# Kernel tuning notes

Hardware: AMD Instinct MI355X
Metric: run time of the kernel (lower is better)

Reference implementation:

```python
"""One inference step (1 trunk layer) of a hybrid autoregressive decoder, for a prompt group and a sample group that share the same weights.

Layer: x += W_merge( g_A*conv_branch + g_B*ssd_branch + g_C*mem_attn_branch ),  x += SwiGLU(RMSNorm(x)); final RMSNorm.
All three token mixers read the same RMSNorm(x) through ONE combined input projection w_in whose columns are
partitioned as [sc_B | sc_C | sc_x | ssm_z | ssm_xBC | ssm_dt | attn_q | gates(3*D_MODEL)].
  A: short gated convolution  y = W_out( B * conv3( C * x_in ) ), depthwise causal width-3 conv.
  B: Mamba-2 SSD, 32 heads x 64, state 128, 4 B/C groups, causal depthwise conv (width 4) on x/B/C, SiLU gate, grouped RMSNorm;
     chunked scan (chunk 128) for the prompt, per-token recurrence for the sample (mathematically identical).
  C: cross-attention (4 heads x 256) into 256 memory tokens, keys/values from RMSNorm(mem).

Inputs:
  x_prompt (BATCH, SEQ, D_MODEL), x_sample (DEC_BATCH, DEC_SEQ, D_MODEL), mem_prompt (BATCH, MEM_LEN, D_MODEL)
  cache_mem_k, cache_mem_v   (DEPTH, DEC_BATCH, MEM_LEN, ATTN_HEADS, ATTN_HEAD_DIM)
  state_conv                 (DEPTH, DEC_BATCH, SC_WIDTH-1, SC_DIM)
  state_ssm_conv             (DEPTH, DEC_BATCH, SSM_CONV-1, SSM_CONV_DIM)
  state_ssm                  (DEPTH, DEC_BATCH, SSM_HEADS, SSM_HEAD_DIM, SSM_STATE)
  followed by the layer weights.
Output tuple:
  (y_prompt (BATCH, SEQ, D_MODEL), y_sample (DEC_BATCH, DEC_SEQ, D_MODEL),
   prompt_mem_k, prompt_mem_v (DEPTH, BATCH, MEM_LEN, ATTN_HEADS, ATTN_HEAD_DIM),
   prompt_conv (DEPTH, BATCH, SC_WIDTH-1, SC_DIM), prompt_ssm_conv (DEPTH, BATCH, SSM_CONV-1, SSM_CONV_DIM),
   prompt_ssm (DEPTH, BATCH, SSM_HEADS, SSM_HEAD_DIM, SSM_STATE),
   sample_conv (DEPTH, DEC_BATCH, SC_WIDTH-1, SC_DIM), sample_ssm_conv (DEPTH, DEC_BATCH, SSM_CONV-1, SSM_CONV_DIM),
   sample_ssm (DEPTH, DEC_BATCH, SSM_HEADS, SSM_HEAD_DIM, SSM_STATE))
"""
import math
import jax, jax.numpy as jnp
from jax import lax
import numpy as np

D_MODEL = 1024
BATCH = 8
SEQ = 2048
DEPTH = 1
DEC_BATCH = 128
DEC_SEQ = 1

RMS_EPS = 1e-6
SC_DIM = D_MODEL
SC_WIDTH = 3
SSM_D_INNER = 2 * D_MODEL
SSM_HEAD_DIM = 64
SSM_HEADS = SSM_D_INNER // SSM_HEAD_DIM
SSM_STATE = 128
SSM_GROUPS = 4
SSM_CONV = 4
SSM_CHUNK = 128
SSM_CONV_DIM = SSM_D_INNER + 2 * SSM_GROUPS * SSM_STATE
MEM_LEN = 256
ATTN_HEADS = 4
ATTN_HEAD_DIM = D_MODEL // ATTN_HEADS
ATTN_DIM = ATTN_HEADS * ATTN_HEAD_DIM
N_BRANCHES = 3
FFN_HIDDEN = ((8 * D_MODEL // 3 + 255) // 256) * 256
IN_SIZES = (SC_DIM, SC_DIM, SC_DIM, SSM_D_INNER, SSM_CONV_DIM, SSM_HEADS, ATTN_DIM, N_BRANCHES * D_MODEL)
IN_COLS = sum(IN_SIZES)


def rmsnorm(x, w, eps=RMS_EPS):
    xf = x.astype(jnp.float32)
    y = xf * lax.rsqrt(jnp.mean(xf * xf, axis=-1, keepdims=True) + eps)
    return (y * w.astype(jnp.float32)).astype(x.dtype)


def group_rmsnorm(x, w, groups, eps=RMS_EPS):
    xf = x.astype(jnp.float32)
    shp = xf.shape
    xg = xf.reshape(shp[:-1] + (groups, shp[-1] // groups))
    xg = xg * lax.rsqrt(jnp.mean(xg * xg, axis=-1, keepdims=True) + eps)
    return (xg.reshape(shp) * w.astype(jnp.float32)).astype(x.dtype)


def causal_depthwise_conv(u, hist, w):
    width = w.shape[0]
    seq = u.shape[1]
    full = jnp.concatenate([hist.astype(u.dtype), u], axis=1)
    out = full[:, 0:seq] * w[0]
    for k in range(1, width):
        out = out + full[:, k:k + seq] * w[k]
    return out, full[:, seq:]


def ssd_chunked(xs, dt, a, bm, cm, s0):
    bsz, seq, nh, hd = xs.shape
    ng, ns = bm.shape[2], bm.shape[3]
    hpg = nh // ng
    q = SSM_CHUNK
    nc = seq // q
    f32 = jnp.float32
    xdt = (xs.astype(f32) * dt[..., None]).reshape(bsz, nc, q, ng, hpg, hd)
    br = bm.astype(f32).reshape(bsz, nc, q, ng, ns)
    cr = cm.astype(f32).reshape(bsz, nc, q, ng, ns)
    acum = jnp.cumsum((dt * a).reshape(bsz, nc, q, ng, hpg), axis=2)
    causal = jnp.tril(jnp.ones((q, q), dtype=bool))[:, :, None, None]
    seg = acum[:, :, :, None] - acum[:, :, None, :]
    lmat = jnp.exp(jnp.where(causal, seg, -jnp.inf))
    cb = jnp.einsum('bcign,bcjgn->bcijg', cr, br)
    y_diag = jnp.einsum('bcijg,bcijgh,bcjghp->bcighp', cb, lmat, xdt)
    decay_states = jnp.exp(acum[:, :, -1:] - acum)
    chunk_states = jnp.einsum('bcjgn,bcjgh,bcjghp->bcghpn', br, decay_states, xdt)
    chunk_decay = jnp.exp(acum[:, :, -1])

    def carry_step(s, inp):
        st, dec = inp
        return s * dec[..., None, None] + st, s

    s_init = s0.astype(f32).reshape(bsz, ng, hpg, hd, ns)
    s_final, s_prev = lax.scan(carry_step, s_init,
                               (jnp.moveaxis(chunk_states, 1, 0), jnp.moveaxis(chunk_decay, 1, 0)))
    s_prev = jnp.moveaxis(s_prev, 0, 1)
    y_off = jnp.einsum('bcign,bcghpn,bcigh->bcighp', cr, s_prev, jnp.exp(acum))
    y = (y_diag + y_off).reshape(bsz, seq, nh, hd)
    return y.astype(xs.dtype), s_final.reshape(bsz, nh, hd, ns).astype(s0.dtype)


def ssd_recurrent(xs, dt, a, bm, cm, s0):
    hpg = xs.shape[2] // bm.shape[2]
    f32 = jnp.float32

    def step(s, inp):
        xt, dtt, bt, ct = inp
        bh = jnp.repeat(bt, hpg, axis=1)
        ch = jnp.repeat(ct, hpg, axis=1)
        s = s * jnp.exp(dtt * a)[..., None, None] + (dtt[..., None] * xt)[..., None] * bh[:, :, None, :]
        return s, jnp.einsum('bhpn,bhn->bhp', s, ch)

    seqs = (jnp.moveaxis(xs.astype(f32), 1, 0), jnp.moveaxis(dt.astype(f32), 1, 0),
            jnp.moveaxis(bm.astype(f32), 1, 0), jnp.moveaxis(cm.astype(f32), 1, 0))
    s_final, ys = lax.scan(step, s0.astype(f32), seqs)
    return jnp.moveaxis(ys, 0, 1).astype(xs.dtype), s_final.astype(s0.dtype)


def mixer_block(xn, mem_k, mem_v, sc_hist, ssm_hist, ssm_s0, ssd_fn,
                w_in, sc_conv_w, w_sc_out, ssm_conv_w, ssm_conv_b, ssm_dt_bias, ssm_a_log, ssm_d,
                ssm_norm_w, w_ssm_out, w_attn_o, w_merge_o):
    bsz, seq, _ = xn.shape
    splits = [int(v) for v in np.cumsum(IN_SIZES)[:-1]]
    sc_b, sc_c, sc_x, z, xbc, dt_raw, q, gates = jnp.split(xn @ w_in, splits, axis=-1)
    conv_u, sc_new = causal_depthwise_conv(sc_c * sc_x, sc_hist, sc_conv_w)
    y_a = (sc_b * conv_u) @ w_sc_out
    xbc_c, ssm_conv_new = causal_depthwise_conv(xbc, ssm_hist, ssm_conv_w)
    xbc_c = jax.nn.silu(xbc_c + ssm_conv_b)
    xs, bm, cm = jnp.split(xbc_c, [SSM_D_INNER, SSM_D_INNER + SSM_GROUPS * SSM_STATE], axis=-1)
    xs = xs.reshape(bsz, seq, SSM_HEADS, SSM_HEAD_DIM)
    bm = bm.reshape(bsz, seq, SSM_GROUPS, SSM_STATE)
    cm = cm.reshape(bsz, seq, SSM_GROUPS, SSM_STATE)
    dt = jax.nn.softplus(dt_raw.astype(jnp.float32) + ssm_dt_bias.astype(jnp.float32))
    a = -jnp.exp(ssm_a_log.astype(jnp.float32))
    y_ssd, ssm_new = ssd_fn(xs, dt, a, bm, cm, ssm_s0)
    y_ssd = (y_ssd + ssm_d[:, None] * xs).reshape(bsz, seq, SSM_D_INNER) * jax.nn.silu(z)
    y_b = group_rmsnorm(y_ssd, ssm_norm_w, SSM_GROUPS) @ w_ssm_out
    qh = q.reshape(bsz, seq, ATTN_HEADS, ATTN_HEAD_DIM)
    scores = jnp.einsum('blhd,bmhd->bhlm', qh, mem_k).astype(jnp.float32) * (ATTN_HEAD_DIM ** -0.5)
    probs = jax.nn.softmax(scores, axis=-1).astype(mem_v.dtype)
    y_c = jnp.einsum('bhlm,bmhd->blhd', probs, mem_v).reshape(bsz, seq, ATTN_DIM) @ w_attn_o
    g_a, g_b, g_c = jnp.split(jax.nn.sigmoid(gates), N_BRANCHES, axis=-1)
    merged = g_a * y_a + g_b * y_b + g_c * y_c
    return merged @ w_merge_o, (sc_new, ssm_conv_new, ssm_new)


def swiglu(xn, w_gate, w_up, w_down):
    return (jax.nn.silu(xn @ w_gate) * (xn @ w_up)) @ w_down


def setup_inputs(seed: int = 0) -> dict:
    key = jax.random.key(seed)
    ks = jax.random.split(key, 32)
    f32 = jnp.float32

    def nrm(k, shape, scale):
        return jax.random.normal(k, shape, f32) * scale

    dt0 = jnp.exp(jax.random.uniform(ks[13], (DEPTH, SSM_HEADS), f32) * (math.log(0.1) - math.log(0.001)) + math.log(0.001))
    return {
        'x_prompt': nrm(ks[0], (BATCH, SEQ, D_MODEL), 1.0),
        'x_sample': nrm(ks[1], (DEC_BATCH, DEC_SEQ, D_MODEL), 1.0),
        'mem_prompt': nrm(ks[2], (BATCH, MEM_LEN, D_MODEL), 1.0),
        'cache_mem_k': nrm(ks[3], (DEPTH, DEC_BATCH, MEM_LEN, ATTN_HEADS, ATTN_HEAD_DIM), 1.0),
        'cache_mem_v': nrm(ks[4], (DEPTH, DEC_BATCH, MEM_LEN, ATTN_HEADS, ATTN_HEAD_DIM), 1.0),
        'state_conv': nrm(ks[5], (DEPTH, DEC_BATCH, SC_WIDTH - 1, SC_DIM), 1.0),
        'state_ssm_conv': nrm(ks[6], (DEPTH, DEC_BATCH, SSM_CONV - 1, SSM_CONV_DIM), 1.0),
        'state_ssm': nrm(ks[7], (DEPTH, DEC_BATCH, SSM_HEADS, SSM_HEAD_DIM, SSM_STATE), 0.2),
        'norm_mix_w': 1.0 + nrm(ks[8], (DEPTH, D_MODEL), 0.02),
        'w_in': nrm(ks[9], (DEPTH, D_MODEL, IN_COLS), D_MODEL ** -0.5),
        'sc_conv_w': nrm(ks[10], (DEPTH, SC_WIDTH, SC_DIM), SC_WIDTH ** -0.5),
        'w_sc_out': nrm(ks[11], (DEPTH, SC_DIM, D_MODEL), SC_DIM ** -0.5),
        'ssm_conv_w': nrm(ks[12], (DEPTH, SSM_CONV, SSM_CONV_DIM), SSM_CONV ** -0.5),
        'ssm_conv_b': nrm(ks[14], (DEPTH, SSM_CONV_DIM), 0.02),
        'ssm_dt_bias': dt0 + jnp.log(-jnp.expm1(-dt0)),
        'ssm_a_log': jnp.log(jax.random.uniform(ks[15], (DEPTH, SSM_HEADS), f32, 1.0, 16.0)),
        'ssm_d': 1.0 + nrm(ks[16], (DEPTH, SSM_HEADS), 0.1),
        'ssm_norm_w': 1.0 + nrm(ks[17], (DEPTH, SSM_D_INNER), 0.02),
        'w_ssm_out': nrm(ks[18], (DEPTH, SSM_D_INNER, D_MODEL), SSM_D_INNER ** -0.5),
        'norm_mem_w': 1.0 + nrm(ks[19], (DEPTH, D_MODEL), 0.02),
        'w_mem_k': nrm(ks[20], (DEPTH, D_MODEL, ATTN_DIM), D_MODEL ** -0.5),
        'w_mem_v': nrm(ks[21], (DEPTH, D_MODEL, ATTN_DIM), D_MODEL ** -0.5),
        'w_attn_o': nrm(ks[22], (DEPTH, ATTN_DIM, D_MODEL), ATTN_DIM ** -0.5),
        'w_merge_o': nrm(ks[23], (DEPTH, D_MODEL, D_MODEL), D_MODEL ** -0.5),
        'norm_ffn_w': 1.0 + nrm(ks[24], (DEPTH, D_MODEL), 0.02),
        'w_ffn_gate': nrm(ks[25], (DEPTH, D_MODEL, FFN_HIDDEN), D_MODEL ** -0.5),
        'w_ffn_up': nrm(ks[26], (DEPTH, D_MODEL, FFN_HIDDEN), D_MODEL ** -0.5),
        'w_ffn_down': nrm(ks[27], (DEPTH, FFN_HIDDEN, D_MODEL), FFN_HIDDEN ** -0.5),
        'norm_final_w': 1.0 + nrm(ks[28], (D_MODEL,), 0.02),
    }


def reference(x_prompt, x_sample, mem_prompt, cache_mem_k, cache_mem_v, state_conv, state_ssm_conv, state_ssm,
              norm_mix_w, w_in, sc_conv_w, w_sc_out, ssm_conv_w, ssm_conv_b, ssm_dt_bias, ssm_a_log, ssm_d,
              ssm_norm_w, w_ssm_out, norm_mem_w, w_mem_k, w_mem_v, w_attn_o, w_merge_o,
              norm_ffn_w, w_ffn_gate, w_ffn_up, w_ffn_down, norm_final_w):
    xp = x_prompt
    xs = x_sample
    bp = xp.shape[0]
    p_mk, p_mv, p_conv, p_ssmc, p_ssm = [], [], [], [], []
    s_conv, s_ssmc, s_ssm = [], [], []
    for l in range(DEPTH):
        layer_w = (w_in[l], sc_conv_w[l], w_sc_out[l], ssm_conv_w[l], ssm_conv_b[l], ssm_dt_bias[l], ssm_a_log[l],
                   ssm_d[l], ssm_norm_w[l], w_ssm_out[l], w_attn_o[l], w_merge_o[l])
        mem_n = rmsnorm(mem_prompt, norm_mem_w[l])
        mk = (mem_n @ w_mem_k[l]).reshape(bp, MEM_LEN, ATTN_HEADS, ATTN_HEAD_DIM)
        mv = (mem_n @ w_mem_v[l]).reshape(bp, MEM_LEN, ATTN_HEADS, ATTN_HEAD_DIM)
        h, (sc_p, ssmc_p, ssm_p) = mixer_block(
            rmsnorm(xp, norm_mix_w[l]), mk, mv,
            jnp.zeros((bp, SC_WIDTH - 1, SC_DIM), xp.dtype),
            jnp.zeros((bp, SSM_CONV - 1, SSM_CONV_DIM), xp.dtype),
            jnp.zeros((bp, SSM_HEADS, SSM_HEAD_DIM, SSM_STATE), xp.dtype),
            ssd_chunked, *layer_w)
        xp = xp + h
        xp = xp + swiglu(rmsnorm(xp, norm_ffn_w[l]), w_ffn_gate[l], w_ffn_up[l], w_ffn_down[l])
        p_mk.append(mk)
        p_mv.append(mv)
        p_conv.append(sc_p)
        p_ssmc.append(ssmc_p)
        p_ssm.append(ssm_p)
        h, (sc_s, ssmc_s, ssm_s) = mixer_block(
            rmsnorm(xs, norm_mix_w[l]), cache_mem_k[l], cache_mem_v[l],
            state_conv[l], state_ssm_conv[l], state_ssm[l],
            ssd_recurrent, *layer_w)
        xs = xs + h
        xs = xs + swiglu(rmsnorm(xs, norm_ffn_w[l]), w_ffn_gate[l], w_ffn_up[l], w_ffn_down[l])
        s_conv.append(sc_s)
        s_ssmc.append(ssmc_s)
        s_ssm.append(ssm_s)
    y_prompt = rmsnorm(xp, norm_final_w)
    y_sample = rmsnorm(xs, norm_final_w)
    return (y_prompt, y_sample, jnp.stack(p_mk), jnp.stack(p_mv), jnp.stack(p_conv), jnp.stack(p_ssmc),
            jnp.stack(p_ssm), jnp.stack(s_conv), jnp.stack(s_ssmc), jnp.stack(s_ssm))
```

## Files before the change

### kernel.hip

```cpp
#ifndef HOST_EMU
#include <hip/hip_runtime.h>
#include <cstdio>
#include <cstdint>
#define DEV __device__ __forceinline__
#define DEVM __device__ __forceinline__
#define LAS __attribute__((address_space(3)))
#define GAS __attribute__((address_space(1)))
#endif

#ifndef CFG_BATCH
#define CFG_BATCH 8
#endif
#ifndef CFG_SEQ
#define CFG_SEQ 2048
#endif
#ifndef CFG_DEC
#define CFG_DEC 128
#endif
constexpr int D = 1024, BATCH = CFG_BATCH, SEQ = CFG_SEQ, DEC = CFG_DEC;
constexpr int MP = BATCH * SEQ;
constexpr int M_ALL = MP + 256;
constexpr int MT_ALL = M_ALL / 256, MT_P = MP / 256;
constexpr int MEM = 256, HEADS = 4, HD = 256;
constexpr int NCH = SEQ / 128;
constexpr int SSM_H = 32, SSM_P = 64, SSM_N = 128, SSM_G = 4, DIN = 2048, XBCW = 3072;
constexpr int W_IN_COLS = 12320, IN_TILES = 49, NIN = IN_TILES * 256;
constexpr int FF = 2816, NGU = 2 * FF, GU_TILES = NGU / 256;
constexpr float EPS = 1e-6f;
static_assert(SEQ % 256 == 0 && DEC <= 256 && DEC % 4 == 0, "shape");

constexpr size_t O_YP = 0;
constexpr size_t O_YS = O_YP + (size_t)MP * D;
constexpr size_t O_MK = O_YS + (size_t)DEC * D;
constexpr size_t O_MV = O_MK + (size_t)BATCH * MEM * D;
constexpr size_t O_PCONV = O_MV + (size_t)BATCH * MEM * D;
constexpr size_t O_PSSMC = O_PCONV + (size_t)BATCH * 2 * D;
constexpr size_t O_PSSM = O_PSSMC + (size_t)BATCH * 3 * XBCW;
constexpr size_t O_SCONV = O_PSSM + (size_t)BATCH * SSM_H * SSM_P * SSM_N;
constexpr size_t O_SSSMC = O_SCONV + (size_t)DEC * 2 * D;
constexpr size_t O_SSSM = O_SSSMC + (size_t)DEC * 3 * XBCW;
constexpr size_t O_END = O_SSSM + (size_t)DEC * SSM_H * SSM_P * SSM_N;

constexpr size_t al256(size_t x) { return (x + 255) & ~(size_t)255; }
constexpr size_t WS_CTL = 0, CTL_BYTES = 1u << 20;
constexpr size_t WS_WIN = WS_CTL + CTL_BYTES;
constexpr size_t WS_WKV = WS_WIN + (size_t)NIN * 1024 * 2;
constexpr size_t WS_WCAT = WS_WKV + (size_t)2048 * 1024 * 2;
constexpr size_t WS_WMO = WS_WCAT + (size_t)1024 * 4096 * 2;
constexpr size_t WS_WGU = WS_WMO + (size_t)1024 * 1024 * 2;
constexpr size_t WS_WD = WS_WGU + (size_t)NGU * 1024 * 2;
constexpr size_t WS_XN = WS_WD + (size_t)1024 * FF * 2;
constexpr size_t WS_MEMN = WS_XN + (size_t)M_ALL * 1024 * 2;
constexpr size_t WS_KB = WS_MEMN + (size_t)BATCH * MEM * 1024 * 2;
constexpr size_t WS_VT = WS_KB + (size_t)BATCH * MEM * 1024 * 2;
constexpr size_t WS_DT = WS_VT + (size_t)BATCH * MEM * 1024 * 2;
constexpr size_t WS_CDEC = WS_DT + (size_t)M_ALL * 32 * 4;
constexpr size_t WS_DUMP = al256(WS_CDEC + (size_t)BATCH * NCH * 32 * 4);
constexpr size_t WS_ACAT = WS_DUMP + (size_t)256 * 1024 * 4;
constexpr size_t WS_U = WS_ACAT + (size_t)M_ALL * 4096 * 2;
constexpr size_t WS_XBC = WS_U + (size_t)M_ALL * 1024 * 2;
constexpr size_t WS_G = WS_XBC + (size_t)M_ALL * 3072 * 2;
constexpr size_t WS_CHST = WS_G + (size_t)M_ALL * 3072 * 2;
constexpr size_t WS_END = WS_CHST + (size_t)BATCH * NCH * 32 * 64 * 128 * 2;
constexpr size_t WS_MERGED = WS_XN, WS_HID = WS_ACAT, WS_XP2B = WS_U, WS_MSCR = WS_XBC, WS_XP2 = WS_XBC;
static_assert((size_t)M_ALL * FF * 2 <= (size_t)M_ALL * 4096 * 2 && (size_t)M_ALL * 1024 * 4 <= (size_t)M_ALL * 3072 * 2, "overlays");
constexpr int CW_BAR = 4096;
constexpr int CW_SS2 = 16384;
constexpr int CW_SS3 = CW_SS2 + M_ALL;
static_assert((size_t)(CW_SS3 + M_ALL) * 4 <= CTL_BYTES, "ctl");

constexpr int RING_BYTES = 135168;
constexpr int LDSCTL_OFF = 139264, MISC_OFF = LDSCTL_OFF + 320, LDS_BYTES = 147456;

typedef unsigned short bf16_t;
typedef short bf16x8 __attribute__((ext_vector_type(8)));
typedef float f32x4 __attribute__((ext_vector_type(4)));
typedef float f32x2 __attribute__((ext_vector_type(2)));
typedef unsigned u32x4 __attribute__((ext_vector_type(4)));
typedef unsigned u32x2 __attribute__((ext_vector_type(2)));

#ifndef HOST_EMU
DEV f32x4 MFMA16(bf16x8 a, bf16x8 b, f32x4 c) { return __builtin_amdgcn_mfma_f32_16x16x32_bf16(a, b, c, 0, 0, 0); }
#define GLDS16(g, l) __builtin_amdgcn_global_load_lds((const unsigned*)(g), (LAS unsigned*)(l), 16, 0, 0)
#define SBAR() __builtin_amdgcn_s_barrier()
#define WAIT_V(n) asm volatile("s_waitcnt vmcnt(" #n ")" ::: "memory")
#define WAIT_L(n) asm volatile("s_waitcnt lgkmcnt(" #n ")" ::: "memory")
#define SETPRIO(n) __builtin_amdgcn_s_setprio(n)
#define SCHEDB() __builtin_amdgcn_sched_barrier(0)
#define WAVE_LDS_SYNC() asm volatile("s_waitcnt lgkmcnt(0)" ::: "memory")
#define BLOCK_SYNC() __syncthreads()
typedef short s16x4_t __attribute__((ext_vector_type(4)));
DEV s16x4_t LDS_TR(const LAS unsigned short* p) { return __builtin_amdgcn_ds_read_tr16_b64_v4i16((LAS s16x4_t*)p); }
#define CFENCE() asm volatile("" ::: "memory")
#define OPAQUE_V(x) asm volatile("" : "+v"(x))
#define OPAQUE_S(x) asm volatile("" : "+s"(x))
DEV int RFL(int v) { return __builtin_amdgcn_readfirstlane(v); }
DEV float SHFL_XOR(float v, int m) { return __shfl_xor(v, m); }
DEV float SHFL(float v, int src) { return __shfl(v, src); }
DEV void ATOMIC_ADD_F32(float* p, float v) { atomicAdd(p, v); }
typedef __bf16 bf16x2_t __attribute__((ext_vector_type(2)));
DEV unsigned cvt_pk_bf16(float lo, float hi) { const f32x2 v = {lo, hi}; return __builtin_bit_cast(unsigned, __builtin_convertvector(v, bf16x2_t)); }
DEV float fast_exp(float x) { return __expf(x); }
DEV float fast_rsqrt(float x) { return rsqrtf(x); }
DEV float fast_rcp(float x) { return __builtin_amdgcn_rcpf(x); }
#endif

DEV unsigned f2bf(float f) { unsigned u = __builtin_bit_cast(unsigned, f); return (u + 0x7fffu + ((u >> 16) & 1u)) >> 16; }
DEV unsigned pk2(float lo, float hi) { return cvt_pk_bf16(lo, hi); }
DEV float bflo(unsigned w) { return __builtin_bit_cast(float, w << 16); }
DEV float bfhi(unsigned w) { return __builtin_bit_cast(float, w & 0xffff0000u); }
DEV float bf1(bf16_t b) { return __builtin_bit_cast(float, (unsigned)b << 16); }
DEV float sigmoidf_(float x) { return fast_rcp(1.0f + fast_exp(-x)); }
DEV float siluf_(float x) { return x * fast_rcp(1.0f + fast_exp(-x)); }
DEV float softplusf_(float x) { return x > 20.f ? x : log1pf(expf(x)); }
DEV float wave_sum(float v) {
#pragma unroll
    for (int o = 1; o < 64; o <<= 1) v += SHFL_XOR(v, o);
    return v;
}
DEV u32x4 pack8(const f32x4& a, const f32x4& b) { u32x4 w; w.x = cvt_pk_bf16(a[0], a[1]); w.y = cvt_pk_bf16(a[2], a[3]); w.z = cvt_pk_bf16(b[0], b[1]); w.w = cvt_pk_bf16(b[2], b[3]); return w; }
DEV void unpack8(const u32x4& w, float (&o)[8]) { o[0] = bflo(w.x); o[1] = bfhi(w.x); o[2] = bflo(w.y); o[3] = bfhi(w.y); o[4] = bflo(w.z); o[5] = bfhi(w.z); o[6] = bflo(w.w); o[7] = bfhi(w.w); }

struct Params {
    const float* in[29];
    float* out;
    unsigned char* ws;
    int ph_lo, ph_hi, dup_ph, dup_sub;
};
enum { I_XP = 0, I_XS, I_MEM, I_CK, I_CV, I_SCONV, I_SSMCONV, I_SSM, I_NMIX, I_WIN, I_SCW, I_WSC, I_SSMCW, I_SSMCB, I_DTB, I_ALOG, I_SSMD, I_SSMNW, I_WSSM,
       I_NMEM, I_WMK, I_WMV, I_WAO, I_WMO, I_NFFN, I_WG, I_WU, I_WDN, I_NFIN };

namespace pg8 {
constexpr int BM = 256, BK = 64, HALF = 128, HTB = HALF * BK * 2, STAGE_BYTES = 8 * HTB, NXCD = 8, WGM = 8;
DEV int lds_byte(int r, int c) { const int st = (r >> 4) * 2 + (c >> 5), rr = r & 15, cc = c & 31, ob = rr * 64 + cc * 2; return st * 1024 + (ob ^ (((ob >> 9) & 1) << 5)); }
DEV void stage_rc(int b, int& R, int& C) { const int st = b / 1024, sb = b % 1024, swz = sb ^ (((sb >> 9) & 1) << 5); R = (st >> 1) * 16 + swz / 64; C = (st & 1) * 32 + (swz % 64) / 2; }
DEV int perm32(int rho) { const int n = rho >> 4, i = rho & 15; return 8 * (i >> 2) + 4 * n + (i & 3); }

struct Unit { const char* A; const char* B; int nt, kind, pm, pn; };
DEV void tile_of(int wgid, int nM, int nN, int& pm, int& pn) {
    const int nwg = nM * nN; { const int q = nwg / NXCD, r = nwg % NXCD, xcd = wgid % NXCD, off = wgid / NXCD; wgid = (xcd < r ? xcd * (q + 1) : r * (q + 1) + (xcd - r) * q) + off; }
    const int nig = WGM * nN, gid = wgid / nig, fm = gid * WGM, gsz = (nM - fm) < WGM ? (nM - fm) : WGM;
    pm = fm + ((wgid % nig) % gsz); pn = (wgid % nig) / gsz;
}

template <class Epi, class Sched>
DEV void gemm_phase(LAS unsigned char* lds, const int PITCH, const Sched& S, const Epi& E) {
    const int tid = threadIdx.x, wid = RFL(tid >> 6), lane = tid & 63, wr = wid >> 2, wc = wid & 3, fr = lane & 15, fq = lane >> 4;
    unsigned voffA[2], voffB[2];
#pragma unroll
    for (int i = 0; i < 2; ++i) { int R, C; stage_rc(tid * 16 + i * 8192, R, C); const int Rb = (R & ~31) + perm32(R & 31);
        voffA[i] = (unsigned)(R * PITCH + C) * 2u; voffB[i] = (unsigned)(Rb * PITCH + C) * 2u; }
    const size_t kstep = (size_t)(BK * 2);
    const size_t hstep = (size_t)HALF * PITCH * 2;
    const unsigned ldsw = (unsigned)wid * 1024u;
    const int aoff = lds_byte(wr * 64 + fr, fq * 8), boff = lds_byte(wc * 32 + fr, fq * 8);
#define PG8_SA(b, h) (((b) * 2 + (h)) * HTB)
#define PG8_SB(b, h) ((4 + (b) * 2 + (h)) * HTB)
#define PG8_STAGE(bufoff, gbase, voff) do { _Pragma("unroll") for (int _i = 0; _i < 2; ++_i) \
        GLDS16((const char*)(gbase) + (voff)[_i], lds + (bufoff) + ldsw + _i * 8192); } while (0)
#define PG8_LDA(dst, b, h) do { _Pragma("unroll") for (int m = 0; m < 4; ++m) _Pragma("unroll") for (int k = 0; k < 2; ++k) dst[m][k] = *(const LAS bf16x8*)(lds + PG8_SA(b, h) + aoff + m * 2048 + k * 1024); } while (0)
#define PG8_LDB(dst, b, h) do { _Pragma("unroll") for (int n = 0; n < 2; ++n) _Pragma("unroll") for (int k = 0; k < 2; ++k) dst[n][k] = *(const LAS bf16x8*)(lds + PG8_SB(b, h) + boff + n * 2048 + k * 1024); } while (0)
#define PG8_MMA(ai, bj, At, Bt) do { SETPRIO(1); _Pragma("unroll") for (int m = 0; m < 4; ++m) _Pragma("unroll") for (int n = 0; n < 2; ++n) _Pragma("unroll") for (int k = 0; k < 2; ++k) \
        acc[ai][bj][m][n] = MFMA16(Bt[n][k], At[m][k], acc[ai][bj][m][n]); SETPRIO(0); } while (0)
    Unit cur, nxt; int ui = 0;
    if (!S.next(0, cur)) return;
    f32x4 acc[2][2][4][2];
#pragma unroll
    for (int a = 0; a < 2; ++a)
#pragma unroll
        for (int b = 0; b < 2; ++b)
#pragma unroll
            for (int m = 0; m < 4; ++m)
#pragma unroll
                for (int n = 0; n < 2; ++n) acc[a][b][m][n] = (f32x4){0.f, 0.f, 0.f, 0.f};
    bf16x8 At[4][2], B0[2][2], B1[2][2];
    const char* cA = cur.A; const char* cB = cur.B;
    PG8_STAGE(PG8_SB(0, 0), cB, voffB); PG8_STAGE(PG8_SB(0, 1), cB + hstep, voffB); PG8_STAGE(PG8_SA(0, 0), cA, voffA); PG8_STAGE(PG8_SA(0, 1), cA + hstep, voffA);
    if (wr == 1) SBAR();
    WAIT_V(2); SBAR();
    PG8_STAGE(PG8_SB(1, 0), cB + kstep, voffB); PG8_STAGE(PG8_SA(1, 0), cA + kstep, voffA); PG8_STAGE(PG8_SB(1, 1), cB + hstep + kstep, voffB);
    WAIT_V(6); SBAR();
    for (;;) {
        const bool has_next = S.next(ui + 1, nxt);
        const char* nA = has_next ? nxt.A : cA; const char* nB = has_next ? nxt.B : cB;
        const int nt = cur.nt;
        for (int t = 0; t < nt; t += 2) {
            const bool last = (t == nt - 2);
            const char* a1 = cA + (size_t)(t + 1) * kstep;
            const char* a2 = last ? nA : cA + (size_t)(t + 2) * kstep; const char* b2 = last ? nB : cB + (size_t)(t + 2) * kstep;
            const char* a3 = a2 + kstep; const char* b3 = b2 + kstep;
            PG8_LDB(B0, 0, 0); PG8_LDB(B1, 0, 1); SCHEDB(); PG8_LDA(At, 0, 0); PG8_STAGE(PG8_SA(1, 1), a1 + hstep, voffA);
            WAIT_V(8); WAIT_L(0); SBAR(); PG8_MMA(0, 0, At, B0); PG8_MMA(0, 1, At, B1); SBAR(); SCHEDB();
            PG8_LDA(At, 0, 1); PG8_STAGE(PG8_SB(0, 0), b2, voffB); PG8_STAGE(PG8_SB(0, 1), b2 + hstep, voffB); PG8_STAGE(PG8_SA(0, 0), a2, voffA);
            WAIT_V(8); WAIT_L(0); SBAR(); PG8_MMA(1, 0, At, B0); PG8_MMA(1, 1, At, B1); SBAR(); SCHEDB();
            PG8_LDB(B0, 1, 0); PG8_LDB(B1, 1, 1); SCHEDB(); PG8_LDA(At, 1, 0); PG8_STAGE(PG8_SA(0, 1), a2 + hstep, voffA);
            WAIT_V(8); WAIT_L(0); SBAR(); PG8_MMA(0, 0, At, B0); PG8_MMA(0, 1, At, B1); SBAR(); SCHEDB();
            PG8_LDA(At, 1, 1); PG8_STAGE(PG8_SB(1, 0), b3, voffB); PG8_STAGE(PG8_SB(1, 1), b3 + hstep, voffB); PG8_STAGE(PG8_SA(1, 0), a3, voffA);
            WAIT_V(8); WAIT_L(0); SBAR(); PG8_MMA(1, 0, At, B0); PG8_MMA(1, 1, At, B1); SBAR(); SCHEDB();
        }
        if (wr == 0) SBAR();
        { int fr_ = fr, fq_ = fq; OPAQUE_V(fr_); OPAQUE_V(fq_); E(acc, cur, wr, wc, fr_, fq_); }
        if (!has_next) break;
#pragma unroll
        for (int a = 0; a < 2; ++a)
#pragma unroll
            for (int b = 0; b < 2; ++b)
#pragma unroll
                for (int m = 0; m < 4; ++m)
#pragma unroll
                    for (int n = 0; n < 2; ++n) acc[a][b][m][n] = (f32x4){0.f, 0.f, 0.f, 0.f};
        cur = nxt; cA = nA; cB = nB; ++ui;
        if (wr == 1) SBAR();
    }
    WAIT_V(0);
    SBAR();
#undef PG8_SA
#undef PG8_SB
#undef PG8_STAGE
#undef PG8_LDA
#undef PG8_LDB
#undef PG8_MMA
}
}
using pg8::Unit;

struct Frame {
    LAS unsigned char* lds;
    unsigned char* ws;
    const Params* P;
    float* out;
    int tid, lane, wave, G, bid;
    int dry, sub;
};
#define WSP(T, off) ((T*)(F.ws + (off)))

DEV void transpose_item(const float* W, int src_pitch, int k0, int n0, bf16_t* WT, size_t dst_pitch, int dst_row0, int dst_k, const float* kscale, LAS float* scr, int lane) {
#pragma unroll 8
    for (int i = 0; i < 32; ++i) { const int kk = 2 * i + (lane >> 5); float v = W[(size_t)(k0 + kk) * src_pitch + n0 + (lane & 31)]; if (kscale) v *= kscale[k0 + kk]; scr[kk * 33 + (lane & 31)] = v; }
    WAVE_LDS_SYNC();
    const int c = lane & 7;
#pragma unroll
    for (int j = 0; j < 4; ++j) { const int n = (lane >> 3) + 8 * j; const LAS float* s = scr + (8 * c) * 33 + n;
        u32x4 o; o.x = pk2(s[0 * 33], s[1 * 33]); o.y = pk2(s[2 * 33], s[3 * 33]); o.z = pk2(s[4 * 33], s[5 * 33]); o.w = pk2(s[6 * 33], s[7 * 33]);
        *(u32x4*)(WT + (size_t)(dst_row0 + n) * dst_pitch + dst_k + 8 * c) = o; }
    WAVE_LDS_SYNC();
}
DEV int win_dst_row(int c) {
    if (c < 1024) return c;
    if (c < 2048) { const int j = (c - 1024) >> 7; return 1024 + 256 * j + ((c - 1024) & 127); }
    if (c < 3072) { const int j = (c - 2048) >> 7; return 1024 + 256 * j + 128 + ((c - 2048) & 127); }
    if (c < 8192) return c;
    if (c < 8224) return 12288 + (c - 8192);
    return c - 32;
}
DEV void rms_row_bf16(const float* xrow, const float* w, bf16_t* orow, int lane) {
    const f32x4* xr = (const f32x4*)xrow + lane; const f32x4* wr_ = (const f32x4*)w + lane;
    f32x4 v[4]; float s = 0.f;
#pragma unroll
    for (int j = 0; j < 4; ++j) { v[j] = xr[64 * j]; s += (v[j][0] * v[j][0] + v[j][1] * v[j][1]) + (v[j][2] * v[j][2] + v[j][3] * v[j][3]); }
    const float rs = fast_rsqrt(wave_sum(s) * (1.f / 1024.f) + EPS);
    u32x2* o8 = (u32x2*)orow + lane;
#pragma unroll
    for (int j = 0; j < 4; ++j) { const f32x4 ww = wr_[64 * j]; u32x2 o; o.x = pk2(v[j][0] * rs * ww[0], v[j][1] * rs * ww[1]); o.y = pk2(v[j][2] * rs * ww[2], v[j][3] * rs * ww[3]); o8[64 * j] = o; }
}
DEV void p0_prep(Frame& F) {
    LAS float* scr = (LAS float*)(F.lds + F.wave * 16384);
    const int gw = F.bid * 8 + F.wave, NGW = F.G * 8, lane = F.lane;
    bf16_t* WIN = WSP(bf16_t, WS_WIN); bf16_t* WKV = WSP(bf16_t, WS_WKV); bf16_t* WCAT = WSP(bf16_t, WS_WCAT); bf16_t* WMO = WSP(bf16_t, WS_WMO);
    bf16_t* WGU = WSP(bf16_t, WS_WGU); bf16_t* WD = WSP(bf16_t, WS_WD);
    constexpr int I0 = 16 * (W_IN_COLS / 32), I1 = 16 * 32, I4 = 32 * 32, I7 = 16 * (FF / 32), I9 = (FF / 64) * 32;
    constexpr int NITEMS = I0 + 2 * I1 + I1 + I4 + I1 + I1 + 2 * I7 + I9;
    for (int it = gw; it < NITEMS; it += NGW) {
        int r = it;
        if (r < I0) { const int nb = W_IN_COLS / 32, kb = r / nb, n0 = 32 * (r % nb); transpose_item(F.P->in[I_WIN], W_IN_COLS, 64 * kb, n0, WIN, 1024, win_dst_row(n0), 64 * kb, nullptr, scr, lane); continue; } r -= I0;
        if (r < I1) { const int kb = r / 32, n0 = 32 * (r % 32); transpose_item(F.P->in[I_WMK], 1024, 64 * kb, n0, WKV, 1024, n0, 64 * kb, nullptr, scr, lane); continue; } r -= I1;
        if (r < I1) { const int kb = r / 32, n0 = 32 * (r % 32); transpose_item(F.P->in[I_WMV], 1024, 64 * kb, n0, WKV, 1024, 1024 + n0, 64 * kb, nullptr, scr, lane); continue; } r -= I1;
        if (r < I1) { const int kb = r / 32, n0 = 32 * (r % 32); transpose_item(F.P->in[I_WSC], 1024, 64 * kb, n0, WCAT, 4096, n0, 64 * kb, nullptr, scr, lane); continue; } r -= I1;
        if (r < I4) { const int kb = r / 32, n0 = 32 * (r % 32); transpose_item(F.P->in[I_WSSM], 1024, 64 * kb, n0, WCAT, 4096, n0, 1024 + 64 * kb, nullptr, scr, lane); continue; } r -= I4;
        if (r < I1) { const int kb = r / 32, n0 = 32 * (r % 32); transpose_item(F.P->in[I_WAO], 1024, 64 * kb, n0, WCAT, 4096, n0, 3072 + 64 * kb, nullptr, scr, lane); continue; } r -= I1;
        if (r < I1) { const int kb = r / 32, n0 = 32 * (r % 32); transpose_item(F.P->in[I_WMO], 1024, 64 * kb, n0, WMO, 1024, n0, 64 * kb, nullptr, scr, lane); continue; } r -= I1;
        if (r < I7) { const int nb = FF / 32, kb = r / nb, n0 = 32 * (r % nb); transpose_item(F.P->in[I_WG], FF, 64 * kb, n0, WGU, 1024, 256 * (n0 >> 7) + (n0 & 127), 64 * kb, F.P->in[I_NFFN], scr, lane); continue; } r -= I7;
        if (r < I7) { const int nb = FF / 32, kb = r / nb, n0 = 32 * (r % nb); transpose_item(F.P->in[I_WU], FF, 64 * kb, n0, WGU, 1024, 256 * (n0 >> 7) + 128 + (n0 & 127), 64 * kb, F.P->in[I_NFFN], scr, lane); continue; } r -= I7;
        { const int kb = r / 32, n0 = 32 * (r % 32); transpose_item(F.P->in[I_WDN], 1024, 64 * kb, n0, WD, FF, n0, 64 * kb, nullptr, scr, lane); }
    }
    { u32x4* z = (u32x4*)(WIN + (size_t)12320 * 1024); const int nz = (NIN - 12320) * 1024 / 8;
      for (int i = F.bid * 512 + F.tid; i < nz; i += F.G * 512) z[i] = (u32x4){0u, 0u, 0u, 0u}; }
    bf16_t* XN = WSP(bf16_t, WS_XN); bf16_t* MEMN = WSP(bf16_t, WS_MEMN);
    for (int m = gw; m < M_ALL; m += NGW) {
        if (m < MP) rms_row_bf16(F.P->in[I_XP] + (size_t)m * D, F.P->in[I_NMIX], XN + (size_t)m * D, lane);
        else if (m < MP + DEC) rms_row_bf16(F.P->in[I_XS] + (size_t)(m - MP) * D, F.P->in[I_NMIX], XN + (size_t)m * D, lane);
        else { u32x4* z = (u32x4*)(XN + (size_t)m * D); z[lane] = (u32x4){0u, 0u, 0u, 0u}; z[lane + 64] = (u32x4){0u, 0u, 0u, 0u}; }
    }
    for (int m = gw; m < BATCH * MEM; m += NGW) rms_row_bf16(F.P->in[I_MEM] + (size_t)m * D, F.P->in[I_NMEM], MEMN + (size_t)m * D, lane);
}

struct SchedP1 {
    const char* XN; const char* WIN; const char* MEMN; const char* WKV; int G, c;
    DEVM bool next(int i, Unit& u) const {
        const int n1 = MT_P * IN_TILES, n2 = BATCH * 8; const long L = (long)i * G + c;
        if (L >= n1 + n2) return false;
        u.nt = 16;
        if (L < n1) { pg8::tile_of((int)L, MT_P, IN_TILES, u.pm, u.pn); u.kind = 0; u.A = XN + (size_t)u.pm * 256 * 1024 * 2; u.B = WIN + (size_t)u.pn * 256 * 1024 * 2; }
        else { pg8::tile_of((int)(L - n1), BATCH, 8, u.pm, u.pn); u.kind = 1; u.A = MEMN + (size_t)u.pm * 256 * 1024 * 2; u.B = WKV + (size_t)u.pn * 256 * 1024 * 2; }
        return true;
    }
};
struct EpiP1 {
    unsigned char* ws; float* out; const float* dtb;
    DEVM void operator()(const f32x4 (&acc)[2][2][4][2], const Unit& u, int wr, int wc, int fr, int fq) const {
        const int cb = wc * 32 + 8 * fq;
        if (u.kind == 1) {
            const int b = u.pm, h = u.pn & 3; const bool isv = u.pn >= 4;
            float* of = out + (isv ? O_MV : O_MK); bf16_t* KB = (bf16_t*)(ws + WS_KB); bf16_t* VT = (bf16_t*)(ws + WS_VT);
#pragma unroll
            for (int ai = 0; ai < 2; ++ai)
#pragma unroll
                for (int m = 0; m < 4; ++m) { const int key = ai * 128 + wr * 64 + m * 16 + fr;
#pragma unroll
                    for (int bj = 0; bj < 2; ++bj) { const int d = bj * 128 + cb; const f32x4 v0 = acc[ai][bj][m][0], v1 = acc[ai][bj][m][1];
                        float* o = of + ((size_t)(b * MEM + key) * HEADS + h) * HD + d; *(f32x4*)o = v0; *(f32x4*)(o + 4) = v1;
                        if (!isv) *(u32x4*)(KB + ((size_t)(b * HEADS + h) * MEM + key) * HD + d) = pack8(v0, v1);
                        else { bf16_t* vt = VT + ((size_t)(b * HEADS + h) * HD + d) * MEM + key;
#pragma unroll
                            for (int e = 0; e < 4; ++e) { vt[(size_t)e * MEM] = (bf16_t)f2bf(v0[e]); vt[(size_t)(e + 4) * MEM] = (bf16_t)f2bf(v1[e]); } } }
                    CFENCE(); }
            return;
        }
        const int pn = u.pn, row0 = u.pm * 256 + wr * 64 + fr;
        if (pn < 4 || (pn >= 12 && pn < 20) || (pn >= 32 && pn < 36)) {
            const int coff = pn < 4 ? pn * 256 : (pn < 20 ? 1024 + (pn - 12) * 256 : 3072 + (pn - 32) * 256);
            bf16_t* O = (bf16_t*)(ws + WS_ACAT);
#pragma unroll
            for (int ai = 0; ai < 2; ++ai)
#pragma unroll
                for (int m = 0; m < 4; ++m) { bf16_t* rp = O + (size_t)(row0 + ai * 128 + m * 16) * 4096 + coff + cb;
#pragma unroll
                    for (int bj = 0; bj < 2; ++bj) *(u32x4*)(rp + bj * 128) = pack8(acc[ai][bj][m][0], acc[ai][bj][m][1]);
                    CFENCE(); }
        } else if (pn < 12) {
            bf16_t* O = (bf16_t*)(ws + WS_U); const int j = pn - 4;
#pragma unroll
            for (int ai = 0; ai < 2; ++ai)
#pragma unroll
                for (int m = 0; m < 4; ++m) *(u32x4*)(O + (size_t)(row0 + ai * 128 + m * 16) * 1024 + 128 * j + cb) = pack8(acc[ai][0][m][0] * acc[ai][1][m][0], acc[ai][0][m][1] * acc[ai][1][m][1]);
        } else if (pn < 32) {
            bf16_t* O = (bf16_t*)(ws + WS_XBC);
#pragma unroll
            for (int ai = 0; ai < 2; ++ai)
#pragma unroll
                for (int m = 0; m < 4; ++m) { bf16_t* rp = O + (size_t)(row0 + ai * 128 + m * 16) * XBCW + (pn - 20) * 256 + cb;
#pragma unroll
                    for (int bj = 0; bj < 2; ++bj) *(u32x4*)(rp + bj * 128) = pack8(acc[ai][bj][m][0], acc[ai][bj][m][1]);
                    CFENCE(); }
        } else if (pn < 48) {
            bf16_t* O = (bf16_t*)(ws + WS_G);
#pragma unroll
            for (int ai = 0; ai < 2; ++ai)
#pragma unroll
                for (int m = 0; m < 4; ++m) { bf16_t* rp = O + (size_t)(row0 + ai * 128 + m * 16) * 3072 + (pn - 36) * 256 + cb;
#pragma unroll
                    for (int bj = 0; bj < 2; ++bj) { f32x4 v0 = acc[ai][bj][m][0], v1 = acc[ai][bj][m][1];
#pragma unroll
                        for (int e = 0; e < 4; ++e) { v0[e] = sigmoidf_(v0[e]); v1[e] = sigmoidf_(v1[e]); }
                        *(u32x4*)(rp + bj * 128) = pack8(v0, v1); }
                    CFENCE(); }
        } else {
            if (wc == 0) { float* O = (float*)(ws + WS_DT); const f32x4 b0 = *(const f32x4*)(dtb + cb), b1 = *(const f32x4*)(dtb + cb + 4);
#pragma unroll
                for (int ai = 0; ai < 2; ++ai)
#pragma unroll
                    for (int m = 0; m < 4; ++m) { f32x4 v0 = acc[ai][0][m][0] + b0, v1 = acc[ai][0][m][1] + b1;
#pragma unroll
                        for (int e = 0; e < 4; ++e) { v0[e] = softplusf_(v0[e]); v1[e] = softplusf_(v1[e]); }
                        float* o = O + (size_t)(row0 + ai * 128 + m * 16) * 32 + cb; *(f32x4*)o = v0; *(f32x4*)(o + 4) = v1; CFENCE(); } }
        }
    }
};
struct SchedP5 {
    const char* ACAT; const char* WCAT; int G, c;
    DEVM bool next(int i, Unit& u) const {
        const int su = i / 3, seg = i - 3 * su; const long L = (long)su * G + c;
        if (L >= MT_P * 4) return false;
        pg8::tile_of((int)L, MT_P, 4, u.pm, u.pn); u.kind = seg; u.nt = seg == 1 ? 32 : 16;
        const size_t koff = (seg == 0 ? 0 : (seg == 1 ? 1024 : 3072)) * 2;
        u.A = ACAT + (size_t)u.pm * 256 * 4096 * 2 + koff; u.B = WCAT + (size_t)u.pn * 256 * 4096 * 2 + koff; return true;
    }
};
struct EpiP5 {
    unsigned char* ws;
    DEVM void operator()(const f32x4 (&acc)[2][2][4][2], const Unit& u, int wr, int wc, int fr, int fq) const {
        const int row0 = u.pm * 256 + wr * 64 + fr, col0 = u.pn * 256 + wc * 32 + 8 * fq, seg = u.kind;
        const bf16_t* Gt = (const bf16_t*)(ws + WS_G) + seg * 1024; float* SC = (float*)(ws + WS_MSCR); bf16_t* MG = (bf16_t*)(ws + WS_MERGED);
#pragma unroll
        for (int ai = 0; ai < 2; ++ai)
#pragma unroll
            for (int m = 0; m < 4; ++m) { const size_t row = (size_t)(row0 + ai * 128 + m * 16);
#pragma unroll
                for (int bj = 0; bj < 2; ++bj) { const int col = col0 + bj * 128; float g[8]; unpack8(*(const u32x4*)(Gt + row * 3072 + col), g);
                    f32x4 v0 = acc[ai][bj][m][0], v1 = acc[ai][bj][m][1];
#pragma unroll
                    for (int e = 0; e < 4; ++e) { v0[e] *= g[e]; v1[e] *= g[4 + e]; }
                    float* sp = SC + row * 1024 + col;
                    if (seg > 0) { v0 += *(const f32x4*)sp; v1 += *(const f32x4*)(sp + 4); }
                    if (seg < 2) { *(f32x4*)sp = v0; *(f32x4*)(sp + 4) = v1; }
                    else *(u32x4*)(MG + row * 1024 + col) = pack8(v0, v1); } }
    }
};
struct SchedPlain {
    const char* A; const char* B; int nM, nN, nt, G, c; size_t pitchB;
    DEVM bool next(int i, Unit& u) const {
        const long L = (long)i * G + c; if (L >= nM * nN) return false;
        pg8::tile_of((int)L, nM, nN, u.pm, u.pn); u.kind = 0; u.nt = nt; u.A = A + (size_t)u.pm * 256 * pitchB; u.B = B + (size_t)u.pn * 256 * pitchB; return true;
    }
};
struct EpiP6 {
    unsigned char* ws; const float* xp; const float* xs;
    DEVM void operator()(const f32x4 (&acc)[2][2][4][2], const Unit& u, int wr, int wc, int fr, int fq) const {
        const int row0 = u.pm * 256 + wr * 64 + fr, col0 = u.pn * 256 + wc * 32 + 8 * fq;
        float* X2 = (float*)(ws + WS_XP2); bf16_t* X2B = (bf16_t*)(ws + WS_XP2B); float* SS = (float*)ws + CW_SS2;
#pragma unroll
        for (int ai = 0; ai < 2; ++ai)
#pragma unroll
            for (int m = 0; m < 4; ++m) { const int row = row0 + ai * 128 + m * 16; float s = 0.f;
                const float* xr = row < MP ? xp + (size_t)row * D : (row < MP + DEC ? xs + (size_t)(row - MP) * D : nullptr);
#pragma unroll
                for (int bj = 0; bj < 2; ++bj) { const int col = col0 + bj * 128; f32x4 v0 = acc[ai][bj][m][0], v1 = acc[ai][bj][m][1];
                    if (xr) { v0 += *(const f32x4*)(xr + col); v1 += *(const f32x4*)(xr + col + 4); }
                    s += (v0[0] * v0[0] + v0[1] * v0[1]) + (v0[2] * v0[2] + v0[3] * v0[3]) + (v1[0] * v1[0] + v1[1] * v1[1]) + (v1[2] * v1[2] + v1[3] * v1[3]);
                    float* o = X2 + (size_t)row * 1024 + col; *(f32x4*)o = v0; *(f32x4*)(o + 4) = v1;
                    *(u32x4*)(X2B + (size_t)row * 1024 + col) = pack8(v0, v1); }
                s += SHFL_XOR(s, 16); s += SHFL_XOR(s, 32);
                if (fq == 0) ATOMIC_ADD_F32(SS + row, s); }
    }
};
struct EpiP7 {
    unsigned char* ws;
    DEVM void operator()(const f32x4 (&acc)[2][2][4][2], const Unit& u, int wr, int wc, int fr, int fq) const {
        const int row0 = u.pm * 256 + wr * 64 + fr, col0 = u.pn * 128 + wc * 32 + 8 * fq;
        const float* SS2 = (const float*)ws + CW_SS2; bf16_t* H = (bf16_t*)(ws + WS_HID);
#pragma unroll
        for (int ai = 0; ai < 2; ++ai)
#pragma unroll
            for (int m = 0; m < 4; ++m) { const int row = row0 + ai * 128 + m * 16; const float rs = fast_rsqrt(SS2[row] * (1.f / 1024.f) + EPS);
                f32x4 h0, h1;
#pragma unroll
                for (int e = 0; e < 4; ++e) { h0[e] = siluf_(rs * acc[ai][0][m][0][e]) * (rs * acc[ai][1][m][0][e]); h1[e] = siluf_(rs * acc[ai][0][m][1][e]) * (rs * acc[ai][1][m][1][e]); }
                *(u32x4*)(H + (size_t)row * FF + col0) = pack8(h0, h1); }
    }
};
struct EpiP8 {
    unsigned char* ws; float* out;
    DEVM void operator()(const f32x4 (&acc)[2][2][4][2], const Unit& u, int wr, int wc, int fr, int fq) const {
        const int row0 = u.pm * 256 + wr * 64 + fr, col0 = u.pn * 256 + wc * 32 + 8 * fq;
        const float* X2 = (const float*)(ws + WS_XP2); float* SS = (float*)ws + CW_SS3;
#pragma unroll
        for (int ai = 0; ai < 2; ++ai)
#pragma unroll
            for (int m = 0; m < 4; ++m) { const int row = row0 + ai * 128 + m * 16; float s = 0.f;
                float* orow = row < MP + DEC ? out + O_YP + (size_t)row * D : (float*)(ws + WS_DUMP) + (size_t)(row - MP) * D;
#pragma unroll
                for (int bj = 0; bj < 2; ++bj) { const int col = col0 + bj * 128; const float* x = X2 + (size_t)row * 1024 + col;
                    const f32x4 v0 = acc[ai][bj][m][0] + *(const f32x4*)x, v1 = acc[ai][bj][m][1] + *(const f32x4*)(x + 4);
                    s += (v0[0] * v0[0] + v0[1] * v0[1]) + (v0[2] * v0[2] + v0[3] * v0[3]) + (v1[0] * v1[0] + v1[1] * v1[1]) + (v1[2] * v1[2] + v1[3] * v1[3]);
                    *(f32x4*)(orow + col) = v0; *(f32x4*)(orow + col + 4) = v1; }
                s += SHFL_XOR(s, 16); s += SHFL_XOR(s, 32);
                if (fq == 0) ATOMIC_ADD_F32(SS + row, s); }
    }
};


DEV void skinny_core(Frame& F, const bf16_t* A, size_t lda, const bf16_t* B, size_t ldb, int K, f32x4 (&acc)[2][2]) {
    const int tid = F.tid, w = F.wave, l15 = F.lane & 15, lq = F.lane >> 4;
    LAS bf16_t* BL = (LAS bf16_t*)F.lds;
    const bf16_t* ap = A + (size_t)(16 * w + l15) * lda + 8 * lq;
    const int r0 = tid >> 5, ch = tid & 31;
    const bf16_t* bp = B + (size_t)((r0 & 31) + (r0 >> 5) * 128) * ldb + 8 * ch;
    u32x4 st[4];
#pragma unroll
    for (int hf = 0; hf < 2; ++hf)
#pragma unroll
        for (int nf = 0; nf < 2; ++nf) acc[hf][nf] = (f32x4){0.f, 0.f, 0.f, 0.f};
    BLOCK_SYNC();
#pragma unroll
    for (int i = 0; i < 4; ++i) { const int r = r0 + 16 * i; st[i] = *(const u32x4*)(B + (size_t)((r & 31) + (r >> 5) * 128) * ldb + 8 * ch); }
#pragma unroll
    for (int i = 0; i < 4; ++i) *(LAS u32x4*)(BL + (r0 + 16 * i) * 264 + 8 * ch) = st[i];
    int cur = 0;
#pragma unroll 1
    for (int k0 = 0; k0 < K; k0 += 256) { bf16x8 a[8];
#pragma unroll
        for (int u = 0; u < 8; ++u) a[u] = *(const bf16x8*)(ap + k0 + 32 * u);
        const bool more = k0 + 256 < K;
        if (more) {
#pragma unroll
            for (int i = 0; i < 4; ++i) { const int r = r0 + 16 * i; st[i] = *(const u32x4*)(B + (size_t)((r & 31) + (r >> 5) * 128) * ldb + k0 + 256 + 8 * ch); } }
        BLOCK_SYNC();
        const LAS bf16_t* bl = BL + cur * (64 * 264);
#pragma unroll
        for (int u = 0; u < 8; ++u)
#pragma unroll
            for (int hf = 0; hf < 2; ++hf)
#pragma unroll
                for (int nf = 0; nf < 2; ++nf) { const bf16x8 x = *(const LAS bf16x8*)(bl + (32 * hf + 16 * nf + l15) * 264 + 32 * u + 8 * lq); acc[hf][nf] = MFMA16(x, a[u], acc[hf][nf]); }
        if (more) {
#pragma unroll
            for (int i = 0; i < 4; ++i) *(LAS u32x4*)(BL + (cur ^ 1) * (64 * 264) + (r0 + 16 * i) * 264 + 8 * ch) = st[i]; }
        cur ^= 1; }
    (void)bp;
}
DEV u32x2 pack4(const f32x4& v) { u32x2 o; o.x = cvt_pk_bf16(v[0], v[1]); o.y = cvt_pk_bf16(v[2], v[3]); return o; }
DEV void sk_inproj_item(Frame& F, int item) {
    const int pn = item >> 2, cg = item & 3, w = F.wave, l15 = F.lane & 15, lq = F.lane >> 4, row = MP + 16 * w + l15;
    f32x4 acc[2][2];
    skinny_core(F, WSP(const bf16_t, WS_XN) + (size_t)MP * 1024, 1024, WSP(const bf16_t, WS_WIN) + (size_t)(pn * 256 + 32 * cg) * 1024, 1024, 1024, acc);
#pragma unroll
    for (int nf = 0; nf < 2; ++nf) { const int cb = 32 * cg + 16 * nf + 4 * lq; f32x4 v0 = acc[0][nf], v1 = acc[1][nf];
        if (pn < 4 || (pn >= 12 && pn < 20) || (pn >= 32 && pn < 36)) { const int coff = pn < 4 ? pn * 256 : (pn < 20 ? 1024 + (pn - 12) * 256 : 3072 + (pn - 32) * 256);
            bf16_t* o = WSP(bf16_t, WS_ACAT) + (size_t)row * 4096 + coff + cb; *(u32x2*)o = pack4(v0); *(u32x2*)(o + 128) = pack4(v1); }
        else if (pn < 12) { *(u32x2*)(WSP(bf16_t, WS_U) + (size_t)row * 1024 + 128 * (pn - 4) + cb) = pack4(v0 * v1); }
        else if (pn < 32) { bf16_t* o = WSP(bf16_t, WS_XBC) + (size_t)row * XBCW + (pn - 20) * 256 + cb; *(u32x2*)o = pack4(v0); *(u32x2*)(o + 128) = pack4(v1); }
        else if (pn < 48) {
#pragma unroll
            for (int e = 0; e < 4; ++e) { v0[e] = sigmoidf_(v0[e]); v1[e] = sigmoidf_(v1[e]); }
            bf16_t* o = WSP(bf16_t, WS_G) + (size_t)row * 3072 + (pn - 36) * 256 + cb; *(u32x2*)o = pack4(v0); *(u32x2*)(o + 128) = pack4(v1); }
        else if (cg == 0) { const f32x4 b = *(const f32x4*)(F.P->in[I_DTB] + cb); f32x4 d;
#pragma unroll
            for (int e = 0; e < 4; ++e) d[e] = softplusf_(v0[e] + b[e]);
            *(f32x4*)(WSP(float, WS_DT) + (size_t)row * 32 + cb) = d; } }
}
DEV void sk_merge_item(Frame& F, int item) {
    const int pn = item >> 2, cg = item & 3, w = F.wave, l15 = F.lane & 15, lq = F.lane >> 4, row = MP + 16 * w + l15;
    const bf16_t* A = WSP(const bf16_t, WS_ACAT) + (size_t)MP * 4096; const bf16_t* W = WSP(const bf16_t, WS_WCAT) + (size_t)(pn * 256 + 32 * cg) * 4096;
    f32x4 m[2][2];
#pragma unroll
    for (int hf = 0; hf < 2; ++hf)
#pragma unroll
        for (int nf = 0; nf < 2; ++nf) m[hf][nf] = (f32x4){0.f, 0.f, 0.f, 0.f};
#pragma unroll 1
    for (int seg = 0; seg < 3; ++seg) { const int koff = seg == 0 ? 0 : (seg == 1 ? 1024 : 3072), K = seg == 1 ? 2048 : 1024;
        f32x4 acc[2][2];
        skinny_core(F, A + koff, 4096, W + koff, 4096, K, acc);
#pragma unroll
        for (int hf = 0; hf < 2; ++hf)
#pragma unroll
            for (int nf = 0; nf < 2; ++nf) { const u32x2 g = *(const u32x2*)(WSP(const bf16_t, WS_G) + (size_t)row * 3072 + seg * 1024 + pn * 256 + 128 * hf + 32 * cg + 16 * nf + 4 * lq);
                m[hf][nf][0] += bflo(g.x) * acc[hf][nf][0]; m[hf][nf][1] += bfhi(g.x) * acc[hf][nf][1]; m[hf][nf][2] += bflo(g.y) * acc[hf][nf][2]; m[hf][nf][3] += bfhi(g.y) * acc[hf][nf][3]; } }
#pragma unroll
    for (int hf = 0; hf < 2; ++hf)
#pragma unroll
        for (int nf = 0; nf < 2; ++nf) *(u32x2*)(WSP(bf16_t, WS_MERGED) + (size_t)row * 1024 + pn * 256 + 128 * hf + 32 * cg + 16 * nf + 4 * lq) = pack4(m[hf][nf]);
}
DEV void sk_mergeo_item(Frame& F, int item) {
    const int pn = item >> 2, cg = item & 3, w = F.wave, l15 = F.lane & 15, lq = F.lane >> 4, s = 16 * w + l15, row = MP + s;
    f32x4 acc[2][2];
    skinny_core(F, WSP(const bf16_t, WS_MERGED) + (size_t)MP * 1024, 1024, WSP(const bf16_t, WS_WMO) + (size_t)(pn * 256 + 32 * cg) * 1024, 1024, 1024, acc);
    float ss = 0.f;
#pragma unroll
    for (int hf = 0; hf < 2; ++hf)
#pragma unroll
        for (int nf = 0; nf < 2; ++nf) { const int col = pn * 256 + 128 * hf + 32 * cg + 16 * nf + 4 * lq; f32x4 v = acc[hf][nf];
            if (s < DEC) v += *(const f32x4*)(F.P->in[I_XS] + (size_t)s * D + col);
            *(f32x4*)(WSP(float, WS_XP2) + (size_t)row * 1024 + col) = v; *(u32x2*)(WSP(bf16_t, WS_XP2B) + (size_t)row * 1024 + col) = pack4(v);
            ss += (v[0] * v[0] + v[1] * v[1]) + (v[2] * v[2] + v[3] * v[3]); }
    ss += SHFL_XOR(ss, 16); ss += SHFL_XOR(ss, 32);
    if (lq == 0) ATOMIC_ADD_F32((float*)F.ws + CW_SS2 + row, ss);
}
DEV void sk_up_item(Frame& F, int item) {
    const int pn = item >> 2, cg = item & 3, w = F.wave, l15 = F.lane & 15, lq = F.lane >> 4, row = MP + 16 * w + l15;
    f32x4 acc[2][2];
    skinny_core(F, WSP(const bf16_t, WS_XP2B) + (size_t)MP * 1024, 1024, WSP(const bf16_t, WS_WGU) + (size_t)(pn * 256 + 32 * cg) * 1024, 1024, 1024, acc);
    const float rs = fast_rsqrt(((const float*)F.ws)[CW_SS2 + row] * (1.f / 1024.f) + EPS);
#pragma unroll
    for (int nf = 0; nf < 2; ++nf) { f32x4 h;
#pragma unroll
        for (int e = 0; e < 4; ++e) h[e] = siluf_(rs * acc[0][nf][e]) * (rs * acc[1][nf][e]);
        *(u32x2*)(WSP(bf16_t, WS_HID) + (size_t)row * FF + pn * 128 + 32 * cg + 16 * nf + 4 * lq) = pack4(h); }
}
DEV void sk_down_item(Frame& F, int item) {
    const int pn = item >> 2, cg = item & 3, w = F.wave, l15 = F.lane & 15, lq = F.lane >> 4, s = 16 * w + l15, row = MP + s;
    f32x4 acc[2][2];
    skinny_core(F, WSP(const bf16_t, WS_HID) + (size_t)MP * FF, FF, WSP(const bf16_t, WS_WD) + (size_t)(pn * 256 + 32 * cg) * FF, FF, FF, acc);
    float ss = 0.f; float* orow = s < DEC ? F.out + O_YS + (size_t)s * D : WSP(float, WS_DUMP) + (size_t)s * D;
#pragma unroll
    for (int hf = 0; hf < 2; ++hf)
#pragma unroll
        for (int nf = 0; nf < 2; ++nf) { const int col = pn * 256 + 128 * hf + 32 * cg + 16 * nf + 4 * lq;
            const f32x4 v = acc[hf][nf] + *(const f32x4*)(WSP(const float, WS_XP2) + (size_t)row * 1024 + col);
            *(f32x4*)(orow + col) = v; ss += (v[0] * v[0] + v[1] * v[1]) + (v[2] * v[2] + v[3] * v[3]); }
    ss += SHFL_XOR(ss, 16); ss += SHFL_XOR(ss, 32);
    if (lq == 0) ATOMIC_ADD_F32((float*)F.ws + CW_SS3 + row, ss);
}

DEV void conv8(const bf16_t* XBC, int rowbase, int t, int col, const float* cw, const float* cbias, float (&o)[8]) {
    const f32x4 b0 = *(const f32x4*)(cbias + col), b1 = *(const f32x4*)(cbias + col + 4);
    float a[8] = {b0[0], b0[1], b0[2], b0[3], b1[0], b1[1], b1[2], b1[3]};
#pragma unroll
    for (int k = 0; k < 4; ++k) { const int tt = t - 3 + k;
        if (tt >= 0) { float x[8]; unpack8(*(const u32x4*)(XBC + (size_t)(rowbase + tt) * XBCW + col), x);
            const f32x4 w0 = *(const f32x4*)(cw + k * XBCW + col), w1 = *(const f32x4*)(cw + k * XBCW + col + 4);
#pragma unroll
            for (int e = 0; e < 4; ++e) { a[e] += w0[e] * x[e]; a[4 + e] += w1[e] * x[4 + e]; } } }
#pragma unroll
    for (int e = 0; e < 8; ++e) o[e] = siluf_(a[e]);
}

DEV bf16x8 tr_frag(const LAS bf16_t* tile, int pitch, int kr0, int c0, int l15, int lq) {
    const LAS bf16_t* p = tile + (kr0 + 8 * lq + (l15 >> 2)) * pitch + c0 + 4 * (l15 & 3);
    const s16x4_t lo = LDS_TR(p), hi = LDS_TR(p + 4 * pitch);
    bf16x8 r; r[0] = lo[0]; r[1] = lo[1]; r[2] = lo[2]; r[3] = lo[3]; r[4] = hi[0]; r[5] = hi[1]; r[6] = hi[2]; r[7] = hi[3]; return r;
}
template <int N, bool SCALE>
DEV void conv_stage_rows(const bf16_t* XBC, int rowbase, int t0, int col, int ja, const float* cw, const float* cbias, LAS bf16_t* dst, int dpitch, const LAS float* rowscale, int hq) {
    float wk[4][8], bs[8], x0[8], x1[8], x2[8];
#pragma unroll
    for (int k = 0; k < 4; ++k) { const f32x4 a = *(const f32x4*)(cw + k * XBCW + col), b = *(const f32x4*)(cw + k * XBCW + col + 4);
#pragma unroll
        for (int e = 0; e < 4; ++e) { wk[k][e] = a[e]; wk[k][4 + e] = b[e]; } }
    { const f32x4 a = *(const f32x4*)(cbias + col), b = *(const f32x4*)(cbias + col + 4);
#pragma unroll
      for (int e = 0; e < 4; ++e) { bs[e] = a[e]; bs[4 + e] = b[e]; } }
    const bf16_t* src = XBC + (size_t)rowbase * XBCW + col; const int tb = t0 + ja;
#pragma unroll
    for (int e = 0; e < 8; ++e) { x0[e] = 0.f; x1[e] = 0.f; x2[e] = 0.f; }
    if (tb >= 3) unpack8(*(const u32x4*)(src + (size_t)(tb - 3) * XBCW), x0);
    if (tb >= 2) unpack8(*(const u32x4*)(src + (size_t)(tb - 2) * XBCW), x1);
    if (tb >= 1) unpack8(*(const u32x4*)(src + (size_t)(tb - 1) * XBCW), x2);
#pragma unroll 8
    for (int jj = 0; jj < N; ++jj) { float x3[8], o[8]; unpack8(*(const u32x4*)(src + (size_t)(tb + jj) * XBCW), x3);
        float sc = 1.f; if (SCALE) sc = rowscale[(ja + jj) * 8 + hq];
#pragma unroll
        for (int e = 0; e < 8; ++e) { o[e] = siluf_(bs[e] + wk[0][e] * x0[e] + wk[1][e] * x1[e] + wk[2][e] * x2[e] + wk[3][e] * x3[e]) * sc; x0[e] = x1[e]; x1[e] = x2[e]; x2[e] = x3[e]; }
        u32x4 pw; pw.x = pk2(o[0], o[1]); pw.y = pk2(o[2], o[3]); pw.z = pk2(o[4], o[5]); pw.w = pk2(o[6], o[7]);
        *(LAS u32x4*)(dst + (ja + jj) * dpitch) = pw; }
}
DEV void chunk_dt_acum(const float* DT, const float* alog, int row0, int g, int hq, int lane, LAS float* acum, LAS float* dtv) {
    const int h = 8 * g + hq; const float a = -expf(alog[h]);
    const float d0 = DT[(size_t)(row0 + 2 * lane) * 32 + h], d1 = DT[(size_t)(row0 + 2 * lane + 1) * 32 + h];
    const float v0 = d0 * a, v1 = v0 + d1 * a; float s = v1;
#pragma unroll
    for (int d = 1; d < 64; d <<= 1) { const float t = SHFL(s, (lane - d) & 63); if (lane >= d) s += t; }
    const float ex = s - v1;
    acum[(2 * lane) * 8 + hq] = ex + v0; acum[(2 * lane + 1) * 8 + hq] = s;
    dtv[(2 * lane) * 8 + hq] = d0; dtv[(2 * lane + 1) * 8 + hq] = d1;
}

DEV void ssd_states_item(Frame& F, int item) {
    const int g = item & 3, c = (item >> 2) % NCH, b = (item >> 2) / NCH;
    const int tid = F.tid, lane = F.lane, w = F.wave, l15 = lane & 15, lq = lane >> 4;
    LAS float* acum = (LAS float*)F.lds; LAS float* dtv = acum + 1024; LAS float* wgt = acum + 2048;
    LAS bf16_t* BL = (LAS bf16_t*)(F.lds + 12288);
    LAS bf16_t* XL = (LAS bf16_t*)(F.lds + 12288 + 34816);
    const bf16_t* XBC = WSP(const bf16_t, WS_XBC); const float* DT = WSP(const float, WS_DT);
    const float* cw = F.P->in[I_SSMCW]; const float* cbias = F.P->in[I_SSMCB];
    const int rowbase = b * SEQ, t0 = c * 128, row0 = rowbase + t0;
    BLOCK_SYNC();
    chunk_dt_acum(DT, F.P->in[I_ALOG], row0, g, w, lane, acum, dtv);
    BLOCK_SYNC();
    for (int i = tid; i < 1024; i += 512) wgt[i] = expf(acum[127 * 8 + (i & 7)] - acum[i]) * dtv[i];
    if (tid < 8) WSP(float, WS_CDEC)[(size_t)(b * NCH + c) * 32 + 8 * g + tid] = expf(acum[127 * 8 + tid]);
    BLOCK_SYNC();
    if (tid < 384) { const int cgI = tid % 48, seg = tid / 48;
        if (cgI < 16) conv_stage_rows<16, false>(XBC, rowbase, t0, DIN + g * 128 + 8 * cgI, 16 * seg, cw, cbias, BL + 8 * cgI, 136, wgt, 0);
        else { const int c2 = cgI - 16, hh = c2 >> 3; conv_stage_rows<16, true>(XBC, rowbase, t0, (8 * g + hh) * 64 + 8 * (c2 & 7), 16 * seg, cw, cbias, XL + 8 * c2, 264, wgt, hh); } }
    BLOCK_SYNC();
    bf16x8 afr[4];
#pragma unroll
    for (int ks = 0; ks < 4; ++ks) afr[ks] = tr_frag(BL, 136, 32 * ks, 16 * w, l15, lq);
    bf16_t* CH = WSP(bf16_t, WS_CHST);
#pragma unroll 1
    for (int hb = 0; hb < 2; ++hb) {
        if (hb) { BLOCK_SYNC();
            { const int c2 = tid & 31, seg = tid >> 5, hh = c2 >> 3; conv_stage_rows<8, true>(XBC, rowbase, t0, (8 * g + 4 + hh) * 64 + 8 * (c2 & 7), 8 * seg, cw, cbias, XL + 8 * c2, 264, wgt, 4 + hh); }
            BLOCK_SYNC(); }
#pragma unroll
        for (int hh = 0; hh < 4; ++hh) { const int h = 8 * g + 4 * hb + hh;
#pragma unroll
            for (int pf = 0; pf < 4; ++pf) { f32x4 a4 = (f32x4){0.f, 0.f, 0.f, 0.f};
#pragma unroll
                for (int ks = 0; ks < 4; ++ks) a4 = MFMA16(afr[ks], tr_frag(XL, 264, 32 * ks, hh * 64 + 16 * pf, l15, lq), a4);
                u32x2 o; o.x = pk2(a4[0], a4[1]); o.y = pk2(a4[2], a4[3]);
                *(u32x2*)(CH + ((size_t)(b * NCH + c) * 32 + h) * 8192 + (16 * pf + l15) * 128 + 16 * w + 4 * lq) = o; } }
    }
}

DEV void attn_item(Frame& F, int item) {
    const int qt = item % (SEQ / 128), h = (item / (SEQ / 128)) & 3, b = item / (SEQ / 128) / 4;
    const int tid = F.tid, lane = F.lane, w = F.wave, l15 = lane & 15, lq = lane >> 4;
    LAS bf16_t* KL = (LAS bf16_t*)F.lds;
    const bf16_t* KBh = WSP(const bf16_t, WS_KB) + (size_t)(b * HEADS + h) * MEM * HD;
    const bf16_t* VTh = WSP(const bf16_t, WS_VT) + (size_t)(b * HEADS + h) * MEM * HD;
    bf16_t* QO = WSP(bf16_t, WS_ACAT) + (size_t)(b * SEQ + qt * 128 + 16 * w + l15) * 4096 + 3072 + h * HD;
    BLOCK_SYNC();
#pragma unroll 4
    for (int it = 0; it < 16; ++it) { const int idx = tid + 512 * it, row = idx >> 5, ch = idx & 31; *(LAS u32x4*)(KL + row * 264 + 8 * ch) = *(const u32x4*)(KBh + row * 256 + 8 * ch); }
    bf16x8 qf[8];
#pragma unroll
    for (int ks = 0; ks < 8; ++ks) qf[ks] = *(const bf16x8*)(QO + 32 * ks + 8 * lq);
    BLOCK_SYNC();
    f32x4 st[16];
#pragma unroll
    for (int kf = 0; kf < 16; ++kf) { f32x4 a4 = (f32x4){0.f, 0.f, 0.f, 0.f};
#pragma unroll
        for (int ks = 0; ks < 8; ++ks) { const bf16x8 afr = *(const LAS bf16x8*)(KL + (16 * kf + l15) * 264 + 32 * ks + 8 * lq); a4 = MFMA16(afr, qf[ks], a4); }
        st[kf] = a4; }
    float mx = -3.0e38f;
#pragma unroll
    for (int kf = 0; kf < 16; ++kf) mx = fmaxf(fmaxf(fmaxf(st[kf][0], st[kf][1]), fmaxf(st[kf][2], st[kf][3])), mx);
    mx = fmaxf(mx, SHFL_XOR(mx, 16)); mx = fmaxf(mx, SHFL_XOR(mx, 32));
    float sum = 0.f;
#pragma unroll
    for (int kf = 0; kf < 16; ++kf)
#pragma unroll
        for (int r = 0; r < 4; ++r) { const float p = fast_exp((st[kf][r] - mx) * 0.0625f); st[kf][r] = p; sum += p; }
    sum += SHFL_XOR(sum, 16); sum += SHFL_XOR(sum, 32);
    const float inv = 1.0f / sum;
    u32x2 pk[16];
#pragma unroll
    for (int kf = 0; kf < 16; ++kf) { pk[kf].x = pk2(st[kf][0] * inv, st[kf][1] * inv); pk[kf].y = pk2(st[kf][2] * inv, st[kf][3] * inv); }
    BLOCK_SYNC();
#pragma unroll 4
    for (int it = 0; it < 16; ++it) { const int idx = tid + 512 * it, row = idx >> 5, ch = idx & 31; *(LAS u32x4*)(KL + row * 264 + 8 * ch) = *(const u32x4*)(VTh + row * 256 + 8 * ch); }
    BLOCK_SYNC();
#pragma unroll
    for (int df = 0; df < 16; ++df) { f32x4 a4 = (f32x4){0.f, 0.f, 0.f, 0.f};
#pragma unroll
        for (int s = 0; s < 8; ++s) { const LAS bf16_t* vp = KL + (16 * df + l15) * 264 + 32 * s + 4 * lq;
            const u32x2 lo = *(const LAS u32x2*)vp, hi = *(const LAS u32x2*)(vp + 16);
            u32x4 av; av.x = lo.x; av.y = lo.y; av.z = hi.x; av.w = hi.y;
            u32x4 bv; bv.x = pk[2 * s].x; bv.y = pk[2 * s].y; bv.z = pk[2 * s + 1].x; bv.w = pk[2 * s + 1].y;
            a4 = MFMA16(__builtin_bit_cast(bf16x8, av), __builtin_bit_cast(bf16x8, bv), a4); }
        u32x2 o; o.x = pk2(a4[0], a4[1]); o.y = pk2(a4[2], a4[3]);
        if (!F.dry) *(u32x2*)(QO + 16 * df + 4 * lq) = o; }
}

DEV void yain_item(Frame& F, int item) {
    const int row = item * 4 + (F.tid >> 7), col = 8 * (F.tid & 127), t = row % SEQ;
    const bf16_t* U = WSP(const bf16_t, WS_U); bf16_t* A = WSP(bf16_t, WS_ACAT) + (size_t)row * 4096 + col; const float* w = F.P->in[I_SCW];
    float u2[8], u1[8], u0[8], sb[8], y[8];
    unpack8(*(const u32x4*)(U + (size_t)row * 1024 + col), u2);
    if (t >= 1) unpack8(*(const u32x4*)(U + (size_t)(row - 1) * 1024 + col), u1); else {
#pragma unroll
        for (int e = 0; e < 8; ++e) u1[e] = 0.f; }
    if (t >= 2) unpack8(*(const u32x4*)(U + (size_t)(row - 2) * 1024 + col), u0); else {
#pragma unroll
        for (int e = 0; e < 8; ++e) u0[e] = 0.f; }
    unpack8(*(const u32x4*)A, sb);
#pragma unroll
    for (int e = 0; e < 8; ++e) y[e] = sb[e] * (w[col + e] * u0[e] + w[1024 + col + e] * u1[e] + w[2048 + col + e] * u2[e]);
    u32x4 o; o.x = pk2(y[0], y[1]); o.y = pk2(y[2], y[3]); o.z = pk2(y[4], y[5]); o.w = pk2(y[6], y[7]);
    if (!F.dry) *(u32x4*)A = o;
}
DEV void pstate_item(Frame& F, int b) {
    const bf16_t* U = WSP(const bf16_t, WS_U); const bf16_t* XBC = WSP(const bf16_t, WS_XBC);
    for (int i = F.tid; i < 2 * 1024; i += 512) { const int k = i >> 10, cc = i & 1023; F.out[O_PCONV + (size_t)(b * 2 + k) * 1024 + cc] = bf1(U[(size_t)(b * SEQ + SEQ - 2 + k) * 1024 + cc]); }
    for (int i = F.tid; i < 3 * XBCW; i += 512) { const int k = i / XBCW, cc = i - k * XBCW; F.out[O_PSSMC + (size_t)(b * 3 + k) * XBCW + cc] = bf1(XBC[(size_t)(b * SEQ + SEQ - 3 + k) * XBCW + cc]); }
}
DEV void s_sconv_item(Frame& F, int item) {
    const int s = item * 4 + (F.tid >> 7), col = 8 * (F.tid & 127), row = MP + s;
    const bf16_t* U = WSP(const bf16_t, WS_U); bf16_t* A = WSP(bf16_t, WS_ACAT) + (size_t)row * 4096 + col; const float* w = F.P->in[I_SCW];
    const float* h0 = F.P->in[I_SCONV] + (size_t)(s * 2) * 1024 + col; const float* h1 = h0 + 1024;
    float un[8], sb[8], y[8];
    unpack8(*(const u32x4*)(U + (size_t)row * 1024 + col), un); unpack8(*(const u32x4*)A, sb);
    float* oc = F.out + O_SCONV + (size_t)(s * 2) * 1024 + col;
#pragma unroll
    for (int e = 0; e < 8; ++e) { y[e] = sb[e] * (w[col + e] * h0[e] + w[1024 + col + e] * h1[e] + w[2048 + col + e] * un[e]); oc[e] = h1[e]; oc[1024 + e] = un[e]; }
    u32x4 o; o.x = pk2(y[0], y[1]); o.y = pk2(y[2], y[3]); o.z = pk2(y[4], y[5]); o.w = pk2(y[6], y[7]);
    if (!F.dry) *(u32x4*)A = o;
}
DEV void s_ssmconv_state_item(Frame& F, int s) {
    const bf16_t* XBC = WSP(const bf16_t, WS_XBC) + (size_t)(MP + s) * XBCW; const float* hist = F.P->in[I_SSMCONV] + (size_t)s * 3 * XBCW; float* o = F.out + O_SSSMC + (size_t)s * 3 * XBCW;
    for (int i = F.tid; i < XBCW; i += 512) { o[i] = hist[XBCW + i]; o[XBCW + i] = hist[2 * XBCW + i]; o[2 * XBCW + i] = bf1(XBC[i]); }
}
DEV void s_ssd_item(Frame& F, int item) {
    const int g = item & 3, s = item >> 2, tid = F.tid, row = MP + s;
    LAS float* xc = (LAS float*)F.lds;
    LAS float* yb = xc + 768;
    LAS float* red = yb + 512;
    const bf16_t* XBC = WSP(const bf16_t, WS_XBC) + (size_t)row * XBCW; const float* hist = F.P->in[I_SSMCONV] + (size_t)s * 3 * XBCW;
    const float* cw = F.P->in[I_SSMCW]; const float* cbias = F.P->in[I_SSMCB];
    const int n4 = (tid & 31) * 4, pb = tid >> 5;
    const float* s0 = F.P->in[I_SSM] + ((size_t)s * 32 + 8 * g) * 8192 + pb * 128 + n4; float* s1 = F.out + O_SSSM + ((size_t)s * 32 + 8 * g) * 8192 + pb * 128 + n4;
    f32x4 so[4];
#pragma unroll
    for (int k = 0; k < 4; ++k) so[k] = *(const f32x4*)(s0 + 16 * k * 128);
    BLOCK_SYNC();
    for (int i = tid; i < 768; i += 512) { const int col = i < 512 ? g * 512 + i : (i < 640 ? DIN + g * 128 + (i - 512) : DIN + 512 + g * 128 + (i - 640));
        const float v = cbias[col] + cw[col] * hist[col] + cw[XBCW + col] * hist[XBCW + col] + cw[2 * XBCW + col] * hist[2 * XBCW + col] + cw[3 * XBCW + col] * bf1(XBC[col]);
        xc[i] = siluf_(v); }
    BLOCK_SYNC();
    const f32x4 Bv = *(const LAS f32x4*)(xc + 512 + n4), Cv = *(const LAS f32x4*)(xc + 640 + n4);
    const bf16_t* Z = WSP(const bf16_t, WS_ACAT) + (size_t)row * 4096 + 1024;
#pragma unroll 1
    for (int hq = 0; hq < 8; ++hq) { const int h = 8 * g + hq; const float dt = WSP(const float, WS_DT)[(size_t)row * 32 + h];
        const float dA = expf(dt * (-expf(F.P->in[I_ALOG][h]))), Dh = F.P->in[I_SSMD][h];
        f32x4 sn_[4];
#pragma unroll
        for (int k = 0; k < 4; ++k) sn_[k] = so[k];
        if (hq < 7) {
#pragma unroll
            for (int k = 0; k < 4; ++k) so[k] = *(const f32x4*)(s0 + (size_t)(hq + 1) * 8192 + 16 * k * 128); }
#pragma unroll
        for (int k = 0; k < 4; ++k) { const int p = pb + 16 * k; const float xv = xc[hq * 64 + p], dx = dt * xv; f32x4 sn;
#pragma unroll
            for (int e = 0; e < 4; ++e) sn[e] = sn_[k][e] * dA + dx * Bv[e];
            *(f32x4*)(s1 + (size_t)hq * 8192 + 16 * k * 128) = sn;
            float y = (sn[0] * Cv[0] + sn[1] * Cv[1]) + (sn[2] * Cv[2] + sn[3] * Cv[3]);
            y += SHFL_XOR(y, 1); y += SHFL_XOR(y, 2); y += SHFL_XOR(y, 4); y += SHFL_XOR(y, 8); y += SHFL_XOR(y, 16);
            if ((tid & 31) == 0) { y += Dh * xv; yb[hq * 64 + p] = y * siluf_(bf1(Z[h * 64 + p])); } } }
    BLOCK_SYNC();
    const float yv = yb[tid]; const float ssw = wave_sum(yv * yv);
    if (F.lane == 0) red[F.wave] = ssw;
    BLOCK_SYNC();
    float tot = 0.f;
#pragma unroll
    for (int i = 0; i < 8; ++i) tot += red[i];
    const float rs = fast_rsqrt(tot * (1.f / 512.f) + EPS);
    if (!F.dry) WSP(bf16_t, WS_ACAT)[(size_t)row * 4096 + 1024 + g * 512 + tid] = (bf16_t)f2bf(yv * rs * F.P->in[I_SSMNW][g * 512 + tid]);
}
DEV void s_attn_item(Frame& F, int item) {
    const int h = item & 3, s = item >> 2, tid = F.tid, lane = F.lane, w = F.wave, row = MP + s;
    LAS float* sc = (LAS float*)F.lds;
    LAS float* part = sc + 256;
    bf16_t* QO = WSP(bf16_t, WS_ACAT) + (size_t)row * 4096 + 3072 + h * HD;
    const float* Kc = F.P->in[I_CK] + ((size_t)s * MEM * HEADS + h) * HD + 4 * lane; const float* Vc = F.P->in[I_CV] + ((size_t)s * MEM * HEADS + h) * HD + 4 * lane;
    BLOCK_SYNC();
    const u32x2 qw = *(const u32x2*)(QO + 4 * lane); const float q0 = bflo(qw.x), q1 = bfhi(qw.x), q2 = bflo(qw.y), q3 = bfhi(qw.y);
#pragma unroll 1
    for (int i0 = 0; i0 < 32; i0 += 8) { f32x4 kv[8];
#pragma unroll
        for (int u = 0; u < 8; ++u) kv[u] = *(const f32x4*)(Kc + (size_t)(32 * w + i0 + u) * (HEADS * HD));
#pragma unroll
        for (int u = 0; u < 8; ++u) { const float d = wave_sum((kv[u][0] * q0 + kv[u][1] * q1) + (kv[u][2] * q2 + kv[u][3] * q3)); if (lane == 0) sc[32 * w + i0 + u] = d * 0.0625f; } }
    BLOCK_SYNC();
    if (w == 0) { const f32x4 v = *(const LAS f32x4*)(sc + 4 * lane); float mx = fmaxf(fmaxf(v[0], v[1]), fmaxf(v[2], v[3]));
#pragma unroll
        for (int o = 1; o < 64; o <<= 1) mx = fmaxf(mx, SHFL_XOR(mx, o));
        f32x4 p; float sm = 0.f;
#pragma unroll
        for (int e = 0; e < 4; ++e) { p[e] = expf(v[e] - mx); sm += p[e]; }
        sm = wave_sum(sm); const float inv = 1.f / sm;
        *(LAS f32x4*)(sc + 4 * lane) = p * inv; }
    BLOCK_SYNC();
    f32x4 acc = (f32x4){0.f, 0.f, 0.f, 0.f};
#pragma unroll 1
    for (int i0 = 0; i0 < 32; i0 += 8) { f32x4 vv[8];
#pragma unroll
        for (int u = 0; u < 8; ++u) vv[u] = *(const f32x4*)(Vc + (size_t)(32 * w + i0 + u) * (HEADS * HD));
#pragma unroll
        for (int u = 0; u < 8; ++u) acc += vv[u] * sc[32 * w + i0 + u]; }
    *(LAS f32x4*)(part + w * 256 + 4 * lane) = acc;
    BLOCK_SYNC();
    if (tid < 256 && !F.dry) { float o = 0.f;
#pragma unroll
        for (int k = 0; k < 8; ++k) o += part[k * 256 + tid];
        QO[tid] = (bf16_t)f2bf(o); }
}

DEV void p3_scan(Frame& F) {
    bf16_t* CH = WSP(bf16_t, WS_CHST); const float* CDEC = WSP(const float, WS_CDEC);
    const int ntask = BATCH * 32 * 64 * 32;
    for (int i = F.bid * 512 + F.tid; i < ntask; i += F.G * 512) {
        const int n4 = (i & 31) * 4, p = (i >> 5) & 63, h = (i >> 11) & 31, b = i >> 16;
        f32x4 S = (f32x4){0.f, 0.f, 0.f, 0.f};
#pragma unroll 1
        for (int c = 0; c < NCH; ++c) { bf16_t* q = CH + ((size_t)(b * NCH + c) * 32 + h) * 8192 + p * 128 + n4; const u32x2 raw = *(const u32x2*)q; const float dec = CDEC[(size_t)(b * NCH + c) * 32 + h];
            u32x2 o; o.x = pk2(S[0], S[1]); o.y = pk2(S[2], S[3]); if (!F.dry) *(u32x2*)q = o;
            S[0] = S[0] * dec + bflo(raw.x); S[1] = S[1] * dec + bfhi(raw.x); S[2] = S[2] * dec + bflo(raw.y); S[3] = S[3] * dec + bfhi(raw.y); }
        *(f32x4*)(F.out + O_PSSM + ((size_t)(b * 32 + h) * 64 + p) * 128 + n4) = S;
    }
}

DEV void ssd_out_item(Frame& F, int item) {
    const int g = item & 3, c = (item >> 2) % NCH, b = (item >> 2) / NCH;
    const int tid = F.tid, lane = F.lane, w = F.wave, l15 = lane & 15, lq = lane >> 4;
    LAS float* acum = (LAS float*)F.lds; LAS float* dtv = acum + 1024;
    LAS bf16_t* CL = (LAS bf16_t*)(F.lds + 8192);
    LAS bf16_t* BL = (LAS bf16_t*)(F.lds + 8192 + 34816);
    LAS bf16_t* XL = (LAS bf16_t*)(F.lds + 8192);
    LAS bf16_t* SL = (LAS bf16_t*)(F.lds + 8192 + 69632);
    LAS bf16_t* MW = (LAS bf16_t*)(F.lds + 8192 + 69632 + 17408) + w * 2176;
    const bf16_t* XBC = WSP(const bf16_t, WS_XBC); const float* DT = WSP(const float, WS_DT);
    const float* cw = F.P->in[I_SSMCW]; const float* cbias = F.P->in[I_SSMCB];
    const int rowbase = b * SEQ, t0 = c * 128, row0 = rowbase + t0;
    BLOCK_SYNC();
    chunk_dt_acum(DT, F.P->in[I_ALOG], row0, g, w, lane, acum, dtv);
    { const int cgI = tid & 31, seg = tid >> 5, isC = cgI >> 4;
      conv_stage_rows<8, false>(XBC, rowbase, t0, DIN + isC * 512 + g * 128 + 8 * (cgI & 15), 8 * seg, cw, cbias, (isC ? CL : BL) + 8 * (cgI & 15), 136, acum, 0); }
    BLOCK_SYNC();
    bf16x8 cfr[4];
#pragma unroll
    for (int ks = 0; ks < 4; ++ks) cfr[ks] = *(const LAS bf16x8*)(CL + (16 * w + l15) * 136 + 32 * ks + 8 * lq);
    f32x4 cb[8];
#pragma unroll
    for (int jf = 0; jf < 8; ++jf) { f32x4 a4 = (f32x4){0.f, 0.f, 0.f, 0.f};
#pragma unroll
        for (int ks = 0; ks < 4; ++ks) { const bf16x8 bfr = *(const LAS bf16x8*)(BL + (16 * jf + l15) * 136 + 32 * ks + 8 * lq); a4 = MFMA16(bfr, cfr[ks], a4); }
        cb[jf] = a4; }
    const int il = 16 * w + l15;
    bf16_t* Zrow = WSP(bf16_t, WS_ACAT) + (size_t)(row0 + il) * 4096 + 1024;
    const bf16_t* SP = WSP(const bf16_t, WS_CHST);
    u32x2 ykeep[8][4]; float ss = 0.f;
#pragma unroll
    for (int a = 0; a < 8; ++a)
#pragma unroll
        for (int pf = 0; pf < 4; ++pf) ykeep[a][pf] = (u32x2){0u, 0u};
#pragma unroll 1
    for (int hq = 0; hq < 8; ++hq) { const int h = 8 * g + hq, hh = hq & 3;
        BLOCK_SYNC();
        if (hh == 0) { const int c2 = tid & 31, seg = tid >> 5;
            conv_stage_rows<8, false>(XBC, rowbase, t0, (8 * g + hq + (c2 >> 3)) * 64 + 8 * (c2 & 7), 8 * seg, cw, cbias, XL + 8 * c2, 264, acum, 0); }
#pragma unroll 1
        for (int it = 0; it < 2; ++it) { const int idx = tid + 512 * it, p = idx >> 4, ch = idx & 15;
            *(LAS u32x4*)(SL + p * 136 + 8 * ch) = *(const u32x4*)(SP + ((size_t)(b * NCH + c) * 32 + h) * 8192 + p * 128 + 8 * ch); }
        const float ai_ = acum[il * 8 + hq];
#pragma unroll
        for (int jf = 0; jf < 8; ++jf) { const int j0 = 16 * jf + 4 * lq; float mv[4];
#pragma unroll
            for (int r = 0; r < 4; ++r) { const int j = j0 + r; const float e = fast_exp(fminf(ai_ - acum[j * 8 + hq], 0.f)) * dtv[j * 8 + hq]; mv[r] = j <= il ? cb[jf][r] * e : 0.f; }
            u32x2 o; o.x = pk2(mv[0], mv[1]); o.y = pk2(mv[2], mv[3]); *(LAS u32x2*)(MW + l15 * 136 + j0) = o; }
        BLOCK_SYNC();
        f32x4 yd[4], yo[4];
#pragma unroll
        for (int pf = 0; pf < 4; ++pf) { yd[pf] = (f32x4){0.f, 0.f, 0.f, 0.f}; yo[pf] = (f32x4){0.f, 0.f, 0.f, 0.f}; }
#pragma unroll
        for (int ks = 0; ks < 4; ++ks) { const bf16x8 mfr = *(const LAS bf16x8*)(MW + l15 * 136 + 32 * ks + 8 * lq);
#pragma unroll
            for (int pf = 0; pf < 4; ++pf) yd[pf] = MFMA16(tr_frag(XL, 264, 32 * ks, hh * 64 + 16 * pf, l15, lq), mfr, yd[pf]); }
#pragma unroll
        for (int ks = 0; ks < 4; ++ks)
#pragma unroll
            for (int pf = 0; pf < 4; ++pf) { const bf16x8 sfr = *(const LAS bf16x8*)(SL + (16 * pf + l15) * 136 + 32 * ks + 8 * lq); yo[pf] = MFMA16(sfr, cfr[ks], yo[pf]); }
        const float ei = expf(ai_), Dh = F.P->in[I_SSMD][h];
#pragma unroll
        for (int pf = 0; pf < 4; ++pf) { const int p0 = 16 * pf + 4 * lq;
            const u32x2 xw = *(const LAS u32x2*)(XL + il * 264 + hh * 64 + p0); const u32x2 zw = *(const u32x2*)(Zrow + h * 64 + p0);
            const float xv[4] = {bflo(xw.x), bfhi(xw.x), bflo(xw.y), bfhi(xw.y)}, zv[4] = {bflo(zw.x), bfhi(zw.x), bflo(zw.y), bfhi(zw.y)}; float y[4];
#pragma unroll
            for (int r = 0; r < 4; ++r) { y[r] = (yd[pf][r] + ei * yo[pf][r] + Dh * xv[r]) * siluf_(zv[r]); ss += y[r] * y[r]; }
            u32x2 yn; yn.x = pk2(y[0], y[1]); yn.y = pk2(y[2], y[3]);
#pragma unroll
            for (int a = 0; a < 7; ++a) ykeep[a][pf] = ykeep[a + 1][pf];
            ykeep[7][pf] = yn; }
    }
    ss += SHFL_XOR(ss, 16); ss += SHFL_XOR(ss, 32);
    const float rs = fast_rsqrt(ss * (1.f / 512.f) + EPS); const float* nw = F.P->in[I_SSMNW] + g * 512;
#pragma unroll
    for (int hq = 0; hq < 8; ++hq)
#pragma unroll
        for (int pf = 0; pf < 4; ++pf) { const int cidx = hq * 64 + 16 * pf + 4 * lq; const f32x4 wv = *(const f32x4*)(nw + cidx); const u32x2 k = ykeep[hq][pf];
            u32x2 o; o.x = pk2(bflo(k.x) * rs * wv[0], bfhi(k.x) * rs * wv[1]); o.y = pk2(bflo(k.y) * rs * wv[2], bfhi(k.y) * rs * wv[3]);
            if (!F.dry) *(u32x2*)(Zrow + g * 512 + cidx) = o; }
}

DEV void p9_final(Frame& F) {
    const int gw = F.bid * 8 + F.wave, NGW = F.G * 8, lane = F.lane; const float* SS3 = (const float*)F.ws + CW_SS3; const f32x4* wv = (const f32x4*)F.P->in[I_NFIN] + lane;
    for (int m = gw; m < MP + DEC; m += NGW) { const float rs = fast_rsqrt(SS3[m] * (1.f / 1024.f) + EPS); f32x4* x = (f32x4*)(F.out + O_YP + (size_t)m * D) + lane;
#pragma unroll
        for (int j = 0; j < 4; ++j) { const f32x4 ww = wv[64 * j]; f32x4 v = x[64 * j]; v = v * rs; v = v * ww; x[64 * j] = v; } }
}

constexpr int N_PHASES = 10;
#ifndef PH_MASK
#define PH_MASK 0x3ff
#endif
#define PH_ON(k) ((PH_MASK >> (k)) & 1)
DEV void run_phase(const Frame& F0, int ph) {
    if (!((PH_MASK >> ph) & 1)) return;
    Frame F = F0;
    OPAQUE_V(F.tid); OPAQUE_S(F.bid); OPAQUE_S(F.G);
    F.lane = F.tid & 63; F.wave = RFL(F.tid >> 6);
    const int G = F.G, bid = F.bid;
    if (ph == 0) { p0_prep(F); }
    else if (ph == 1) {
        SchedP1 S{(const char*)(F.ws + WS_XN), (const char*)(F.ws + WS_WIN), (const char*)(F.ws + WS_MEMN), (const char*)(F.ws + WS_WKV), G, bid};
        EpiP1 E{F.ws, F.out, F.P->in[I_DTB]};
        { const int hb = G / 2; if (bid >= hb) for (int it = bid - hb; it < IN_TILES * 4; it += G - hb) sk_inproj_item(F, it); }
        BLOCK_SYNC();
        pg8::gemm_phase(F.lds, 1024, S, E);
    } else if (ph == 2) {
        constexpr int N_ATT = BATCH * HEADS * (SEQ / 128), N_ST = BATCH * NCH * 4, N_SATT = DEC * 4, N_YA = MP / 4, N_SSC = DEC / 4, N_SST = DEC, N_PST = BATCH;
        constexpr int TOT = N_ATT + N_ST + N_SATT + N_YA + N_SSC + N_SST + N_PST;
        const int nk = bid < TOT ? (TOT - 1 - bid) / G + 1 : 0;
        for (int k = 0; k < nk; ++k) { int r = bid + ((bid & 1) ? nk - 1 - k : k) * G;
            Frame Fi = F; OPAQUE_V(Fi.tid); Fi.lane = Fi.tid & 63;
            if (r < N_ATT) { if (F.sub & 1) attn_item(Fi, r); continue; } r -= N_ATT;
            if (r < N_ST) { if (F.sub & 2) ssd_states_item(Fi, r); continue; } r -= N_ST;
            if (r < N_SATT) { if (F.sub & 4) s_attn_item(Fi, r); continue; } r -= N_SATT;
            if (r < N_YA) { if (F.sub & 16) yain_item(Fi, r); continue; } r -= N_YA;
            if (r < N_SSC) { if (F.sub & 32) s_sconv_item(Fi, r); continue; } r -= N_SSC;
            if (r < N_SST) { if (F.sub & 32) s_ssmconv_state_item(Fi, r); continue; } r -= N_SST;
            if (F.sub & 32) pstate_item(Fi, r); }
    } else if (ph == 3) { p3_scan(F); }
    else if (ph == 4) {
        constexpr int N_OUT = BATCH * NCH * 4, TOT = N_OUT + DEC * 4;
        const int nk = bid < TOT ? (TOT - 1 - bid) / G + 1 : 0;
        for (int k = 0; k < nk; ++k) { const int r = bid + ((bid & 1) ? nk - 1 - k : k) * G; Frame Fi = F; OPAQUE_V(Fi.tid); Fi.lane = Fi.tid & 63;
            if (r < N_OUT) { if (F.sub & 1) ssd_out_item(Fi, r); } else { if (F.sub & 8) s_ssd_item(Fi, r - N_OUT); } }
    }
    else if (ph == 5) {
        SchedP5 S{(const char*)(F.ws + WS_ACAT), (const char*)(F.ws + WS_WCAT), G, bid}; EpiP5 E{F.ws};
        for (int it = bid; it < 16; it += G) sk_merge_item(F, it);
        BLOCK_SYNC();
        pg8::gemm_phase(F.lds, 4096, S, E);
    } else if (ph == 6) {
        SchedPlain S{(const char*)(F.ws + WS_MERGED), (const char*)(F.ws + WS_WMO), MT_P, 4, 16, G, bid, (size_t)1024 * 2}; EpiP6 E{F.ws, F.P->in[I_XP], F.P->in[I_XS]};
        for (int it = bid; it < 16; it += G) sk_mergeo_item(F, it);
        BLOCK_SYNC();
        pg8::gemm_phase(F.lds, 1024, S, E);
    } else if (ph == 7) {
        SchedPlain S{(const char*)(F.ws + WS_XP2B), (const char*)(F.ws + WS_WGU), MT_P, GU_TILES, 16, G, bid, (size_t)1024 * 2}; EpiP7 E{F.ws};
        { const int hb = G / 2; if (bid >= hb) for (int it = bid - hb; it < GU_TILES * 4; it += G - hb) sk_up_item(F, it); }
        BLOCK_SYNC();
        pg8::gemm_phase(F.lds, 1024, S, E);
    } else if (ph == 8) {
        SchedPlain S{(const char*)(F.ws + WS_HID), (const char*)(F.ws + WS_WD), MT_P, 4, FF / 64, G, bid, (size_t)FF * 2}; EpiP8 E{F.ws, F.out};
        for (int it = bid; it < 16; it += G) sk_down_item(F, it);
        BLOCK_SYNC();
        pg8::gemm_phase(F.lds, FF, S, E);
    } else if (ph == 9) { p9_final(F); }
}

#ifndef HOST_EMU
#define XB_TMO      128
#define XB_XCNT(j)  (256  + 64 * (j))
#define XB_XSUB(j)  (1280 + 64 * (j))
#define XB_XGEN(j)  (2304 + 64 * (j))
#define XB_TOP      3328
#define XB_TOPGEN   3392
#define XCD_BAR_WORDS 3456
#define XB_SPIN_CAP (1u << 18)
__device__ __forceinline__ unsigned xb_ld(unsigned* p)              { return __hip_atomic_load(p, __ATOMIC_RELAXED, __HIP_MEMORY_SCOPE_AGENT); }
__device__ __forceinline__ unsigned xb_add(unsigned* p, unsigned v) { return __hip_atomic_fetch_add(p, v, __ATOMIC_RELAXED, __HIP_MEMORY_SCOPE_AGENT); }
__device__ __forceinline__ unsigned xb_xcc_id() { return (unsigned)__builtin_amdgcn_s_getreg((3 << 11) | 20) & 0xFu; }
#define XB_SPIN(cond, bar) do { unsigned _sp = 0; while (cond) { __builtin_amdgcn_s_sleep(1); \
    if ((++_sp & 255u) == 0u) { if (xb_ld(&(bar)[XB_TMO])) break; if (_sp > XB_SPIN_CAP) { atomicAdd(&(bar)[XB_TMO], 1u); break; } } } } while (0)
struct XcdBarrier { unsigned* bar; unsigned x; volatile LAS unsigned* st; };
__device__ __forceinline__ XcdBarrier xcd_barrier_post(unsigned* bar, volatile LAS unsigned* st) {
    XcdBarrier b; b.bar = bar; b.x = xb_xcc_id(); b.st = st;
    if (threadIdx.x == 0) (void)xb_add(&bar[XB_XCNT(b.x)], 1u);
    return b;
}
__device__ __forceinline__ void xcd_barrier_complete(unsigned* bar, unsigned x, unsigned& nloc, unsigned& nx) {
    const unsigned G = gridDim.x * gridDim.y * gridDim.z;
    unsigned sum, cnt, mine, sp = 0u;
    for (;;) {
        sum = 0u; cnt = 0u; mine = 0u;
#pragma unroll
        for (unsigned j = 0; j < 16; ++j) { const unsigned c = xb_ld(&bar[XB_XCNT(j)]); sum += c; cnt += (c > 0u) ? 1u : 0u; mine = (j == x) ? c : mine; }
        if (sum == G) break;
        __builtin_amdgcn_s_sleep(1);
        if ((++sp & 255u) == 0u) { if (xb_ld(&bar[XB_TMO])) break; if (sp > XB_SPIN_CAP) { atomicAdd(&bar[XB_TMO], 1u); break; } }
    }
    nloc = mine > 0u ? mine : 1u; nx = cnt > 0u ? cnt : 1u;
}
__device__ __forceinline__ void xcd_barrier(const XcdBarrier& b) {
    asm volatile("s_waitcnt vmcnt(0)" ::: "memory");
    __syncthreads();
    if (threadIdx.x == 0) {
        unsigned* bar = b.bar;
        __builtin_amdgcn_s_waitcnt(0);
        unsigned nloc = b.st[0], nx = b.st[1];
        if (nloc == 0u) { xcd_barrier_complete(bar, b.x, nloc, nx); b.st[0] = nloc; b.st[1] = nx; }
        const unsigned old = xb_add(&bar[XB_XSUB(b.x)], 1u);
        const unsigned gen = old / nloc;
        if (old + 1u == (gen + 1u) * nloc) {
            __builtin_amdgcn_fence(__ATOMIC_RELEASE, "agent");
            asm volatile("s_waitcnt vmcnt(0)" ::: "memory");
            const unsigned og = xb_add(&bar[XB_TOP], 1u);
            const unsigned tg = og / nx;
            if (og + 1u == (tg + 1u) * nx) xb_add(&bar[XB_TOPGEN], 1u);
            else XB_SPIN(xb_ld(&bar[XB_TOPGEN]) == tg, bar);
            __builtin_amdgcn_fence(__ATOMIC_ACQUIRE, "agent");
            xb_add(&bar[XB_XGEN(b.x)], 1u);
            asm volatile("s_waitcnt vmcnt(0)" ::: "memory");
        } else {
            XB_SPIN(xb_ld(&bar[XB_XGEN(b.x)]) == gen, bar);
            __builtin_amdgcn_fence(__ATOMIC_ACQUIRE, "agent");
            asm volatile("s_waitcnt vmcnt(0)" ::: "memory");
        }
    }
    __syncthreads();
}

__global__ void __launch_bounds__(512, 2) fwd_kernel(Params P) {
    extern __shared__ __attribute__((aligned(16))) unsigned char lds_raw[];
    Frame F;
    F.lds = (LAS unsigned char*)lds_raw; F.ws = P.ws; F.out = P.out; F.P = &P;
    F.tid = threadIdx.x; F.lane = F.tid & 63; F.wave = __builtin_amdgcn_readfirstlane(F.tid >> 6); F.G = gridDim.x; F.bid = blockIdx.x; F.dry = 0; F.sub = 0xff;
    volatile LAS unsigned* MISC = (volatile LAS unsigned*)(F.lds + MISC_OFF);
    for (int u = F.tid; u < (LDS_BYTES - LDSCTL_OFF) / 4; u += 512) ((LAS unsigned*)(F.lds + LDSCTL_OFF))[u] = 0u;
    __syncthreads();
    const bool multi = (P.ph_hi - P.ph_lo) > 1;
    XcdBarrier bar; bar.bar = (unsigned*)(P.ws + WS_CTL) + CW_BAR; bar.x = 0; bar.st = nullptr;
    if (multi) bar = xcd_barrier_post((unsigned*)(P.ws + WS_CTL) + CW_BAR, MISC + 8);
#define RUN_PH(k) if (P.ph_lo <= (k) && (k) < P.ph_hi) { if ((k) == P.dup_ph) { F.dry = 1; F.sub = P.dup_sub; run_phase(F, (k)); xcd_barrier(bar); F.dry = 0; F.sub = 0xff; } run_phase(F, (k)); if ((k) + 1 < P.ph_hi) xcd_barrier(bar); }
    RUN_PH(0) RUN_PH(1) RUN_PH(2) RUN_PH(3) RUN_PH(4) RUN_PH(5) RUN_PH(6) RUN_PH(7) RUN_PH(8) RUN_PH(9)
#undef RUN_PH
}

#ifndef N_LAUNCH_MODE
#define N_LAUNCH_MODE 0
#endif
extern "C" void kernel_launch(void* const* d_in, const int* in_sizes, int n_in, void* d_out, int out_size, void* d_ws, size_t ws_size, hipStream_t stream) {
    static int grid = 0;
    if (grid == 0) {
        if (n_in != 29 || ws_size < WS_END) { fprintf(stderr, "kernel_launch: unexpected shapes (n_in %d out %d ws %zu need %zu)\n", n_in, out_size, ws_size, (size_t)WS_END); grid = -1; return; }
        int dev = 0, cus = 0;
        if (hipGetDevice(&dev) != hipSuccess || hipDeviceGetAttribute(&cus, hipDeviceAttributeMultiprocessorCount, dev) != hipSuccess) { grid = -1; return; }
        if (hipFuncSetAttribute((const void*)fwd_kernel, hipFuncAttributeMaxDynamicSharedMemorySize, LDS_BYTES) != hipSuccess) { fprintf(stderr, "kernel_launch: hipFuncSetAttribute failed\n"); grid = -1; return; }
        (void)hipGetLastError();
        grid = cus;
    }
    if (grid < 0) return;
    (void)hipMemsetAsync((char*)d_ws + WS_CTL, 0, CTL_BYTES, stream);
    Params P{};
    for (int i = 0; i < 29; ++i) P.in[i] = (const float*)d_in[i];
    P.out = (float*)d_out; P.ws = (unsigned char*)d_ws;
#ifndef DUP_PH
#define DUP_PH (-1)
#endif
#ifndef DUP_SUB
#define DUP_SUB 0xff
#endif
    P.dup_ph = DUP_PH; P.dup_sub = DUP_SUB;
#if N_LAUNCH_MODE == 0
    P.ph_lo = 0; P.ph_hi = N_PHASES;
    hipLaunchKernelGGL(fwd_kernel, dim3(grid), dim3(512), LDS_BYTES, stream, P);
#else
    for (int ph = 0; ph < N_PHASES; ++ph) { P.ph_lo = ph; P.ph_hi = ph + 1; hipLaunchKernelGGL(fwd_kernel, dim3(grid), dim3(512), LDS_BYTES, stream, P); }
#endif
}
#endif
```

Measured before the change: 1.567 ms.

## Split-K the sample-path skinny GEMMs with atomics and batch loads in conv/yain

The decode-sample skinny GEMMs (merge, merge-out, down) are split along K into many more work items whose partial results are combined with float atomics into fp32 scratch or output rows. The merged activations become fp32, and the FFN RMSNorm sum of squares is computed inside the up-projection item. The final norm for sample rows is now computed in p9, and residual rows are pre-copied. Separately, the conv stage, yain item and weight transpose now issue all their global loads before computing, raising memory-level parallelism. This spreads the latency-bound skinny work over more blocks but adds atomic traffic, extra copies and register pressure.

Result: faster. 1.473 ms (-6.0%).

```diff
diff --git a/kernel.hip b/kernel.hip
--- a/kernel.hip
+++ b/kernel.hip
@@ -67,7 +67,8 @@
 constexpr int CW_BAR = 4096;
 constexpr int CW_SS2 = 16384;
 constexpr int CW_SS3 = CW_SS2 + M_ALL;
-static_assert((size_t)(CW_SS3 + M_ALL) * 4 <= CTL_BYTES, "ctl");
+constexpr int CW_SM = 65536;
+static_assert(CW_SS3 + M_ALL <= CW_SM && (size_t)(CW_SM + 128 * 1024) * 4 <= CTL_BYTES, "ctl");
 
 constexpr int RING_BYTES = 135168;
 constexpr int LDSCTL_OFF = 139264, MISC_OFF = LDSCTL_OFF + 320, LDS_BYTES = 147456;
@@ -235,8 +236,11 @@
 #define WSP(T, off) ((T*)(F.ws + (off)))
 
 DEV void transpose_item(const float* W, int src_pitch, int k0, int n0, bf16_t* WT, size_t dst_pitch, int dst_row0, int dst_k, const float* kscale, LAS float* scr, int lane) {
-#pragma unroll 8
-    for (int i = 0; i < 32; ++i) { const int kk = 2 * i + (lane >> 5); float v = W[(size_t)(k0 + kk) * src_pitch + n0 + (lane & 31)]; if (kscale) v *= kscale[k0 + kk]; scr[kk * 33 + (lane & 31)] = v; }
+    float v[32];
+#pragma unroll
+    for (int i = 0; i < 32; ++i) { const int kk = 2 * i + (lane >> 5); v[i] = W[(size_t)(k0 + kk) * src_pitch + n0 + (lane & 31)]; }
+#pragma unroll
+    for (int i = 0; i < 32; ++i) { const int kk = 2 * i + (lane >> 5); float x = v[i]; if (kscale) x *= kscale[k0 + kk]; scr[kk * 33 + (lane & 31)] = x; }
     WAVE_LDS_SYNC();
     const int c = lane & 7;
 #pragma unroll
@@ -469,12 +473,13 @@
 };
 
 
-DEV void skinny_core(Frame& F, const bf16_t* A, size_t lda, const bf16_t* B, size_t ldb, int K, f32x4 (&acc)[2][2]) {
+template <bool AF32, bool SUMSQ>
+DEV void skinny_core(Frame& F, const void* A_, size_t lda, const bf16_t* B, size_t ldb, int K, f32x4 (&acc)[2][2], float& ssq) {
     const int tid = F.tid, w = F.wave, l15 = F.lane & 15, lq = F.lane >> 4;
     LAS bf16_t* BL = (LAS bf16_t*)F.lds;
-    const bf16_t* ap = A + (size_t)(16 * w + l15) * lda + 8 * lq;
+    const bf16_t* ap = (const bf16_t*)A_ + (size_t)(16 * w + l15) * lda + 8 * lq;
+    const float* apf = (const float*)A_ + (size_t)(16 * w + l15) * lda + 8 * lq;
     const int r0 = tid >> 5, ch = tid & 31;
-    const bf16_t* bp = B + (size_t)((r0 & 31) + (r0 >> 5) * 128) * ldb + 8 * ch;
     u32x4 st[4];
 #pragma unroll
     for (int hf = 0; hf < 2; ++hf)
@@ -488,8 +493,15 @@
     int cur = 0;
 #pragma unroll 1
     for (int k0 = 0; k0 < K; k0 += 256) { bf16x8 a[8];
-#pragma unroll
-        for (int u = 0; u < 8; ++u) a[u] = *(const bf16x8*)(ap + k0 + 32 * u);
+        if (AF32) { f32x4 lo[8], hi[8];
+#pragma unroll
+            for (int u = 0; u < 8; ++u) { lo[u] = *(const f32x4*)(apf + k0 + 32 * u); hi[u] = *(const f32x4*)(apf + k0 + 32 * u + 4); }
+#pragma unroll
+            for (int u = 0; u < 8; ++u) { a[u] = __builtin_bit_cast(bf16x8, pack8(lo[u], hi[u]));
+                if (SUMSQ) ssq += (lo[u][0] * lo[u][0] + lo[u][1] * lo[u][1]) + (lo[u][2] * lo[u][2] + lo[u][3] * lo[u][3]) + (hi[u][0] * hi[u][0] + hi[u][1] * hi[u][1]) + (hi[u][2] * hi[u][2] + hi[u][3] * hi[u][3]); } }
+        else {
+#pragma unroll
+            for (int u = 0; u < 8; ++u) a[u] = *(const bf16x8*)(ap + k0 + 32 * u); }
         const bool more = k0 + 256 < K;
         if (more) {
 #pragma unroll
@@ -506,13 +518,12 @@
 #pragma unroll
             for (int i = 0; i < 4; ++i) *(LAS u32x4*)(BL + (cur ^ 1) * (64 * 264) + (r0 + 16 * i) * 264 + 8 * ch) = st[i]; }
         cur ^= 1; }
-    (void)bp;
 }
 DEV u32x2 pack4(const f32x4& v) { u32x2 o; o.x = cvt_pk_bf16(v[0], v[1]); o.y = cvt_pk_bf16(v[2], v[3]); return o; }
 DEV void sk_inproj_item(Frame& F, int item) {
     const int pn = item >> 2, cg = item & 3, w = F.wave, l15 = F.lane & 15, lq = F.lane >> 4, row = MP + 16 * w + l15;
     f32x4 acc[2][2];
-    skinny_core(F, WSP(const bf16_t, WS_XN) + (size_t)MP * 1024, 1024, WSP(const bf16_t, WS_WIN) + (size_t)(pn * 256 + 32 * cg) * 1024, 1024, 1024, acc);
+    float dummy = 0.f; skinny_core<false, false>(F, WSP(const bf16_t, WS_XN) + (size_t)MP * 1024, 1024, WSP(const bf16_t, WS_WIN) + (size_t)(pn * 256 + 32 * cg) * 1024, 1024, 1024, acc, dummy);
 #pragma unroll
     for (int nf = 0; nf < 2; ++nf) { const int cb = 32 * cg + 16 * nf + 4 * lq; f32x4 v0 = acc[0][nf], v1 = acc[1][nf];
         if (pn < 4 || (pn >= 12 && pn < 20) || (pn >= 32 && pn < 36)) { const int coff = pn < 4 ? pn * 256 : (pn < 20 ? 1024 + (pn - 12) * 256 : 3072 + (pn - 32) * 256);
@@ -529,47 +540,36 @@
             *(f32x4*)(WSP(float, WS_DT) + (size_t)row * 32 + cb) = d; } }
 }
 DEV void sk_merge_item(Frame& F, int item) {
-    const int pn = item >> 2, cg = item & 3, w = F.wave, l15 = F.lane & 15, lq = F.lane >> 4, row = MP + 16 * w + l15;
-    const bf16_t* A = WSP(const bf16_t, WS_ACAT) + (size_t)MP * 4096; const bf16_t* W = WSP(const bf16_t, WS_WCAT) + (size_t)(pn * 256 + 32 * cg) * 4096;
-    f32x4 m[2][2];
-#pragma unroll
-    for (int hf = 0; hf < 2; ++hf)
-#pragma unroll
-        for (int nf = 0; nf < 2; ++nf) m[hf][nf] = (f32x4){0.f, 0.f, 0.f, 0.f};
-#pragma unroll 1
-    for (int seg = 0; seg < 3; ++seg) { const int koff = seg == 0 ? 0 : (seg == 1 ? 1024 : 3072), K = seg == 1 ? 2048 : 1024;
-        f32x4 acc[2][2];
-        skinny_core(F, A + koff, 4096, W + koff, 4096, K, acc);
+    const int pc = item >> 3, kc = item & 7, pn = pc >> 2, cg = pc & 3, w = F.wave, l15 = F.lane & 15, lq = F.lane >> 4, s = 16 * w + l15, row = MP + s;
+    const int seg = kc < 2 ? 0 : (kc < 6 ? 1 : 2), koff = 512 * kc;
+    f32x4 acc[2][2]; float dummy = 0.f;
+    skinny_core<false, false>(F, WSP(const bf16_t, WS_ACAT) + (size_t)MP * 4096 + koff, 4096, WSP(const bf16_t, WS_WCAT) + (size_t)(pn * 256 + 32 * cg) * 4096 + koff, 4096, 512, acc, dummy);
+    if (s < DEC) { float* SM = (float*)F.ws + CW_SM + (size_t)s * 1024;
 #pragma unroll
         for (int hf = 0; hf < 2; ++hf)
 #pragma unroll
-            for (int nf = 0; nf < 2; ++nf) { const u32x2 g = *(const u32x2*)(WSP(const bf16_t, WS_G) + (size_t)row * 3072 + seg * 1024 + pn * 256 + 128 * hf + 32 * cg + 16 * nf + 4 * lq);
-                m[hf][nf][0] += bflo(g.x) * acc[hf][nf][0]; m[hf][nf][1] += bfhi(g.x) * acc[hf][nf][1]; m[hf][nf][2] += bflo(g.y) * acc[hf][nf][2]; m[hf][nf][3] += bfhi(g.y) * acc[hf][nf][3]; } }
-#pragma unroll
-    for (int hf = 0; hf < 2; ++hf)
-#pragma unroll
-        for (int nf = 0; nf < 2; ++nf) *(u32x2*)(WSP(bf16_t, WS_MERGED) + (size_t)row * 1024 + pn * 256 + 128 * hf + 32 * cg + 16 * nf + 4 * lq) = pack4(m[hf][nf]);
+            for (int nf = 0; nf < 2; ++nf) { const int col = pn * 256 + 128 * hf + 32 * cg + 16 * nf + 4 * lq; const u32x2 g = *(const u32x2*)(WSP(const bf16_t, WS_G) + (size_t)row * 3072 + seg * 1024 + col);
+                ATOMIC_ADD_F32(SM + col, bflo(g.x) * acc[hf][nf][0]); ATOMIC_ADD_F32(SM + col + 1, bfhi(g.x) * acc[hf][nf][1]);
+                ATOMIC_ADD_F32(SM + col + 2, bflo(g.y) * acc[hf][nf][2]); ATOMIC_ADD_F32(SM + col + 3, bfhi(g.y) * acc[hf][nf][3]); } }
 }
 DEV void sk_mergeo_item(Frame& F, int item) {
-    const int pn = item >> 2, cg = item & 3, w = F.wave, l15 = F.lane & 15, lq = F.lane >> 4, s = 16 * w + l15, row = MP + s;
-    f32x4 acc[2][2];
-    skinny_core(F, WSP(const bf16_t, WS_MERGED) + (size_t)MP * 1024, 1024, WSP(const bf16_t, WS_WMO) + (size_t)(pn * 256 + 32 * cg) * 1024, 1024, 1024, acc);
-    float ss = 0.f;
-#pragma unroll
-    for (int hf = 0; hf < 2; ++hf)
-#pragma unroll
-        for (int nf = 0; nf < 2; ++nf) { const int col = pn * 256 + 128 * hf + 32 * cg + 16 * nf + 4 * lq; f32x4 v = acc[hf][nf];
-            if (s < DEC) v += *(const f32x4*)(F.P->in[I_XS] + (size_t)s * D + col);
-            *(f32x4*)(WSP(float, WS_XP2) + (size_t)row * 1024 + col) = v; *(u32x2*)(WSP(bf16_t, WS_XP2B) + (size_t)row * 1024 + col) = pack4(v);
-            ss += (v[0] * v[0] + v[1] * v[1]) + (v[2] * v[2] + v[3] * v[3]); }
-    ss += SHFL_XOR(ss, 16); ss += SHFL_XOR(ss, 32);
-    if (lq == 0) ATOMIC_ADD_F32((float*)F.ws + CW_SS2 + row, ss);
+    const int pc = item >> 2, kc = item & 3, pn = pc >> 2, cg = pc & 3, w = F.wave, l15 = F.lane & 15, lq = F.lane >> 4, s = 16 * w + l15;
+    f32x4 acc[2][2]; float dummy = 0.f;
+    skinny_core<true, false>(F, (const float*)F.ws + CW_SM + 256 * kc, 1024, WSP(const bf16_t, WS_WMO) + (size_t)(pn * 256 + 32 * cg) * 1024 + 256 * kc, 1024, 256, acc, dummy);
+    if (s < DEC) { float* X = WSP(float, WS_XP2) + (size_t)(MP + s) * 1024;
+#pragma unroll
+        for (int hf = 0; hf < 2; ++hf)
+#pragma unroll
+            for (int nf = 0; nf < 2; ++nf) { const int col = pn * 256 + 128 * hf + 32 * cg + 16 * nf + 4 * lq;
+#pragma unroll
+                for (int e = 0; e < 4; ++e) ATOMIC_ADD_F32(X + col + e, acc[hf][nf][e]); } }
 }
 DEV void sk_up_item(Frame& F, int item) {
     const int pn = item >> 2, cg = item & 3, w = F.wave, l15 = F.lane & 15, lq = F.lane >> 4, row = MP + 16 * w + l15;
-    f32x4 acc[2][2];
-    skinny_core(F, WSP(const bf16_t, WS_XP2B) + (size_t)MP * 1024, 1024, WSP(const bf16_t, WS_WGU) + (size_t)(pn * 256 + 32 * cg) * 1024, 1024, 1024, acc);
-    const float rs = fast_rsqrt(((const float*)F.ws)[CW_SS2 + row] * (1.f / 1024.f) + EPS);
+    f32x4 acc[2][2]; float ssq = 0.f;
+    skinny_core<true, true>(F, WSP(const float, WS_XP2) + (size_t)MP * 1024, 1024, WSP(const bf16_t, WS_WGU) + (size_t)(pn * 256 + 32 * cg) * 1024, 1024, 1024, acc, ssq);
+    ssq += SHFL_XOR(ssq, 16); ssq += SHFL_XOR(ssq, 32);
+    const float rs = fast_rsqrt(ssq * (1.f / 1024.f) + EPS);
 #pragma unroll
     for (int nf = 0; nf < 2; ++nf) { f32x4 h;
 #pragma unroll
@@ -577,18 +577,19 @@
         *(u32x2*)(WSP(bf16_t, WS_HID) + (size_t)row * FF + pn * 128 + 32 * cg + 16 * nf + 4 * lq) = pack4(h); }
 }
 DEV void sk_down_item(Frame& F, int item) {
-    const int pn = item >> 2, cg = item & 3, w = F.wave, l15 = F.lane & 15, lq = F.lane >> 4, s = 16 * w + l15, row = MP + s;
-    f32x4 acc[2][2];
-    skinny_core(F, WSP(const bf16_t, WS_HID) + (size_t)MP * FF, FF, WSP(const bf16_t, WS_WD) + (size_t)(pn * 256 + 32 * cg) * FF, FF, FF, acc);
-    float ss = 0.f; float* orow = s < DEC ? F.out + O_YS + (size_t)s * D : WSP(float, WS_DUMP) + (size_t)s * D;
-#pragma unroll
-    for (int hf = 0; hf < 2; ++hf)
-#pragma unroll
-        for (int nf = 0; nf < 2; ++nf) { const int col = pn * 256 + 128 * hf + 32 * cg + 16 * nf + 4 * lq;
-            const f32x4 v = acc[hf][nf] + *(const f32x4*)(WSP(const float, WS_XP2) + (size_t)row * 1024 + col);
-            *(f32x4*)(orow + col) = v; ss += (v[0] * v[0] + v[1] * v[1]) + (v[2] * v[2] + v[3] * v[3]); }
-    ss += SHFL_XOR(ss, 16); ss += SHFL_XOR(ss, 32);
-    if (lq == 0) ATOMIC_ADD_F32((float*)F.ws + CW_SS3 + row, ss);
+    const int pc = item / 11, kc = item - 11 * pc, pn = pc >> 2, cg = pc & 3, w = F.wave, l15 = F.lane & 15, lq = F.lane >> 4, s = 16 * w + l15;
+    f32x4 acc[2][2]; float dummy = 0.f;
+    skinny_core<false, false>(F, WSP(const bf16_t, WS_HID) + (size_t)MP * FF + 256 * kc, FF, WSP(const bf16_t, WS_WD) + (size_t)(pn * 256 + 32 * cg) * FF + 256 * kc, FF, 256, acc, dummy);
+    if (s < DEC) { float* O = F.out + O_YS + (size_t)s * D;
+#pragma unroll
+        for (int hf = 0; hf < 2; ++hf)
+#pragma unroll
+            for (int nf = 0; nf < 2; ++nf) { const int col = pn * 256 + 128 * hf + 32 * cg + 16 * nf + 4 * lq;
+#pragma unroll
+                for (int e = 0; e < 4; ++e) ATOMIC_ADD_F32(O + col + e, acc[hf][nf][e]); } }
+}
+DEV void copy_sample_rows(Frame& F, const float* src, float* dst) {
+    for (int i = F.bid * 512 + F.tid; i < DEC * 256; i += F.G * 512) ((f32x4*)dst)[i] = ((const f32x4*)src)[i];
 }
 
 DEV void conv8(const bf16_t* XBC, int rowbase, int t, int col, const float* cw, const float* cbias, float (&o)[8]) {
@@ -611,6 +612,10 @@
 }
 template <int N, bool SCALE>
 DEV void conv_stage_rows(const bf16_t* XBC, int rowbase, int t0, int col, int ja, const float* cw, const float* cbias, LAS bf16_t* dst, int dpitch, const LAS float* rowscale, int hq) {
+    const bf16_t* src = XBC + (size_t)rowbase * XBCW + col; const int tb = t0 + ja;
+    u32x4 raw[N + 3];
+#pragma unroll
+    for (int i = 0; i < N + 3; ++i) { raw[i] = (u32x4){0u, 0u, 0u, 0u}; if (tb - 3 + i >= 0) raw[i] = *(const u32x4*)(src + (size_t)(tb - 3 + i) * XBCW); }
     float wk[4][8], bs[8], x0[8], x1[8], x2[8];
 #pragma unroll
     for (int k = 0; k < 4; ++k) { const f32x4 a = *(const f32x4*)(cw + k * XBCW + col), b = *(const f32x4*)(cw + k * XBCW + col + 4);
@@ -619,14 +624,10 @@
     { const f32x4 a = *(const f32x4*)(cbias + col), b = *(const f32x4*)(cbias + col + 4);
 #pragma unroll
       for (int e = 0; e < 4; ++e) { bs[e] = a[e]; bs[4 + e] = b[e]; } }
-    const bf16_t* src = XBC + (size_t)rowbase * XBCW + col; const int tb = t0 + ja;
-#pragma unroll
-    for (int e = 0; e < 8; ++e) { x0[e] = 0.f; x1[e] = 0.f; x2[e] = 0.f; }
-    if (tb >= 3) unpack8(*(const u32x4*)(src + (size_t)(tb - 3) * XBCW), x0);
-    if (tb >= 2) unpack8(*(const u32x4*)(src + (size_t)(tb - 2) * XBCW), x1);
-    if (tb >= 1) unpack8(*(const u32x4*)(src + (size_t)(tb - 1) * XBCW), x2);
-#pragma unroll 8
-    for (int jj = 0; jj < N; ++jj) { float x3[8], o[8]; unpack8(*(const u32x4*)(src + (size_t)(tb + jj) * XBCW), x3);
+    SCHEDB();
+    unpack8(raw[0], x0); unpack8(raw[1], x1); unpack8(raw[2], x2);
+#pragma unroll
+    for (int jj = 0; jj < N; ++jj) { float x3[8], o[8]; unpack8(raw[jj + 3], x3);
         float sc = 1.f; if (SCALE) sc = rowscale[(ja + jj) * 8 + hq];
 #pragma unroll
         for (int e = 0; e < 8; ++e) { o[e] = siluf_(bs[e] + wk[0][e] * x0[e] + wk[1][e] * x1[e] + wk[2][e] * x2[e] + wk[3][e] * x3[e]) * sc; x0[e] = x1[e]; x1[e] = x2[e]; x2[e] = x3[e]; }
@@ -659,9 +660,10 @@
     for (int i = tid; i < 1024; i += 512) wgt[i] = expf(acum[127 * 8 + (i & 7)] - acum[i]) * dtv[i];
     if (tid < 8) WSP(float, WS_CDEC)[(size_t)(b * NCH + c) * 32 + 8 * g + tid] = expf(acum[127 * 8 + tid]);
     BLOCK_SYNC();
-    if (tid < 384) { const int cgI = tid % 48, seg = tid / 48;
-        if (cgI < 16) conv_stage_rows<16, false>(XBC, rowbase, t0, DIN + g * 128 + 8 * cgI, 16 * seg, cw, cbias, BL + 8 * cgI, 136, wgt, 0);
-        else { const int c2 = cgI - 16, hh = c2 >> 3; conv_stage_rows<16, true>(XBC, rowbase, t0, (8 * g + hh) * 64 + 8 * (c2 & 7), 16 * seg, cw, cbias, XL + 8 * c2, 264, wgt, hh); } }
+#pragma unroll 1
+    for (int task = tid; task < 768; task += 512) { const int cgI = task % 48, seg = task / 48;
+        if (cgI < 16) conv_stage_rows<8, false>(XBC, rowbase, t0, DIN + g * 128 + 8 * cgI, 8 * seg, cw, cbias, BL + 8 * cgI, 136, wgt, 0);
+        else { const int c2 = cgI - 16, hh = c2 >> 3; conv_stage_rows<8, true>(XBC, rowbase, t0, (8 * g + hh) * 64 + 8 * (c2 & 7), 8 * seg, cw, cbias, XL + 8 * c2, 264, wgt, hh); } }
     BLOCK_SYNC();
     bf16x8 afr[4];
 #pragma unroll
@@ -734,21 +736,25 @@
 }
 
 DEV void yain_item(Frame& F, int item) {
-    const int row = item * 4 + (F.tid >> 7), col = 8 * (F.tid & 127), t = row % SEQ;
-    const bf16_t* U = WSP(const bf16_t, WS_U); bf16_t* A = WSP(bf16_t, WS_ACAT) + (size_t)row * 4096 + col; const float* w = F.P->in[I_SCW];
-    float u2[8], u1[8], u0[8], sb[8], y[8];
-    unpack8(*(const u32x4*)(U + (size_t)row * 1024 + col), u2);
-    if (t >= 1) unpack8(*(const u32x4*)(U + (size_t)(row - 1) * 1024 + col), u1); else {
-#pragma unroll
-        for (int e = 0; e < 8; ++e) u1[e] = 0.f; }
-    if (t >= 2) unpack8(*(const u32x4*)(U + (size_t)(row - 2) * 1024 + col), u0); else {
-#pragma unroll
-        for (int e = 0; e < 8; ++e) u0[e] = 0.f; }
-    unpack8(*(const u32x4*)A, sb);
-#pragma unroll
-    for (int e = 0; e < 8; ++e) y[e] = sb[e] * (w[col + e] * u0[e] + w[1024 + col + e] * u1[e] + w[2048 + col + e] * u2[e]);
-    u32x4 o; o.x = pk2(y[0], y[1]); o.y = pk2(y[2], y[3]); o.z = pk2(y[4], y[5]); o.w = pk2(y[6], y[7]);
-    if (!F.dry) *(u32x4*)A = o;
+    const bf16_t* U = WSP(const bf16_t, WS_U); const float* w = F.P->in[I_SCW];
+    const int col = 8 * (F.tid & 127), r0 = item * 16 + (F.tid >> 7);
+    u32x4 ru[4][3], rs[4];
+#pragma unroll
+    for (int q = 0; q < 4; ++q) { const int row = r0 + 4 * q, t = row % SEQ;
+#pragma unroll
+        for (int k = 0; k < 3; ++k) { ru[q][k] = (u32x4){0u, 0u, 0u, 0u}; if (t - 2 + k >= 0) ru[q][k] = *(const u32x4*)(U + (size_t)(row - 2 + k) * 1024 + col); }
+        rs[q] = *(const u32x4*)(WSP(const bf16_t, WS_ACAT) + (size_t)row * 4096 + col); }
+    const f32x4 w0a = *(const f32x4*)(w + col), w0b = *(const f32x4*)(w + col + 4), w1a = *(const f32x4*)(w + 1024 + col), w1b = *(const f32x4*)(w + 1024 + col + 4),
+                w2a = *(const f32x4*)(w + 2048 + col), w2b = *(const f32x4*)(w + 2048 + col + 4);
+    const float w0[8] = {w0a[0], w0a[1], w0a[2], w0a[3], w0b[0], w0b[1], w0b[2], w0b[3]}, w1[8] = {w1a[0], w1a[1], w1a[2], w1a[3], w1b[0], w1b[1], w1b[2], w1b[3]},
+                w2[8] = {w2a[0], w2a[1], w2a[2], w2a[3], w2b[0], w2b[1], w2b[2], w2b[3]};
+#pragma unroll
+    for (int q = 0; q < 4; ++q) { float u0[8], u1[8], u2[8], sb[8], y[8];
+        unpack8(ru[q][0], u0); unpack8(ru[q][1], u1); unpack8(ru[q][2], u2); unpack8(rs[q], sb);
+#pragma unroll
+        for (int e = 0; e < 8; ++e) y[e] = sb[e] * (w0[e] * u0[e] + w1[e] * u1[e] + w2[e] * u2[e]);
+        u32x4 o; o.x = pk2(y[0], y[1]); o.y = pk2(y[2], y[3]); o.z = pk2(y[4], y[5]); o.w = pk2(y[6], y[7]);
+        if (!F.dry) *(u32x4*)(WSP(bf16_t, WS_ACAT) + (size_t)(r0 + 4 * q) * 4096 + col) = o; }
 }
 DEV void pstate_item(Frame& F, int b) {
     const bf16_t* U = WSP(const bf16_t, WS_U); const bf16_t* XBC = WSP(const bf16_t, WS_XBC);
@@ -954,9 +960,16 @@
 
 DEV void p9_final(Frame& F) {
     const int gw = F.bid * 8 + F.wave, NGW = F.G * 8, lane = F.lane; const float* SS3 = (const float*)F.ws + CW_SS3; const f32x4* wv = (const f32x4*)F.P->in[I_NFIN] + lane;
-    for (int m = gw; m < MP + DEC; m += NGW) { const float rs = fast_rsqrt(SS3[m] * (1.f / 1024.f) + EPS); f32x4* x = (f32x4*)(F.out + O_YP + (size_t)m * D) + lane;
-#pragma unroll
-        for (int j = 0; j < 4; ++j) { const f32x4 ww = wv[64 * j]; f32x4 v = x[64 * j]; v = v * rs; v = v * ww; x[64 * j] = v; } }
+    for (int m = gw; m < MP + DEC; m += NGW) { f32x4* x = (f32x4*)(F.out + O_YP + (size_t)m * D) + lane; f32x4 v[4]; float rs;
+#pragma unroll
+        for (int j = 0; j < 4; ++j) v[j] = x[64 * j];
+        if (m < MP) rs = fast_rsqrt(SS3[m] * (1.f / 1024.f) + EPS);
+        else { float s = 0.f;
+#pragma unroll
+            for (int j = 0; j < 4; ++j) s += (v[j][0] * v[j][0] + v[j][1] * v[j][1]) + (v[j][2] * v[j][2] + v[j][3] * v[j][3]);
+            rs = fast_rsqrt(wave_sum(s) * (1.f / 1024.f) + EPS); }
+#pragma unroll
+        for (int j = 0; j < 4; ++j) { const f32x4 ww = wv[64 * j]; f32x4 o = v[j] * rs; o = o * ww; x[64 * j] = o; } }
 }
 
 constexpr int N_PHASES = 10;
@@ -978,7 +991,7 @@
         BLOCK_SYNC();
         pg8::gemm_phase(F.lds, 1024, S, E);
     } else if (ph == 2) {
-        constexpr int N_ATT = BATCH * HEADS * (SEQ / 128), N_ST = BATCH * NCH * 4, N_SATT = DEC * 4, N_YA = MP / 4, N_SSC = DEC / 4, N_SST = DEC, N_PST = BATCH;
+        constexpr int N_ATT = BATCH * HEADS * (SEQ / 128), N_ST = BATCH * NCH * 4, N_SATT = DEC * 4, N_YA = MP / 16, N_SSC = DEC / 4, N_SST = DEC, N_PST = BATCH;
         constexpr int TOT = N_ATT + N_ST + N_SATT + N_YA + N_SSC + N_SST + N_PST;
         const int nk = bid < TOT ? (TOT - 1 - bid) / G + 1 : 0;
         for (int k = 0; k < nk; ++k) { int r = bid + ((bid & 1) ? nk - 1 - k : k) * G;
@@ -999,22 +1012,24 @@
     }
     else if (ph == 5) {
         SchedP5 S{(const char*)(F.ws + WS_ACAT), (const char*)(F.ws + WS_WCAT), G, bid}; EpiP5 E{F.ws};
-        for (int it = bid; it < 16; it += G) sk_merge_item(F, it);
+        copy_sample_rows(F, F.P->in[I_XS], WSP(float, WS_XP2) + (size_t)MP * 1024);
+        for (int it = bid; it < 128; it += G) sk_merge_item(F, it);
         BLOCK_SYNC();
         pg8::gemm_phase(F.lds, 4096, S, E);
     } else if (ph == 6) {
         SchedPlain S{(const char*)(F.ws + WS_MERGED), (const char*)(F.ws + WS_WMO), MT_P, 4, 16, G, bid, (size_t)1024 * 2}; EpiP6 E{F.ws, F.P->in[I_XP], F.P->in[I_XS]};
-        for (int it = bid; it < 16; it += G) sk_mergeo_item(F, it);
+        for (int it = bid; it < 64; it += G) sk_mergeo_item(F, it);
         BLOCK_SYNC();
         pg8::gemm_phase(F.lds, 1024, S, E);
     } else if (ph == 7) {
         SchedPlain S{(const char*)(F.ws + WS_XP2B), (const char*)(F.ws + WS_WGU), MT_P, GU_TILES, 16, G, bid, (size_t)1024 * 2}; EpiP7 E{F.ws};
+        copy_sample_rows(F, WSP(const float, WS_XP2) + (size_t)MP * 1024, F.out + O_YS);
         { const int hb = G / 2; if (bid >= hb) for (int it = bid - hb; it < GU_TILES * 4; it += G - hb) sk_up_item(F, it); }
         BLOCK_SYNC();
         pg8::gemm_phase(F.lds, 1024, S, E);
     } else if (ph == 8) {
         SchedPlain S{(const char*)(F.ws + WS_HID), (const char*)(F.ws + WS_WD), MT_P, 4, FF / 64, G, bid, (size_t)FF * 2}; EpiP8 E{F.ws, F.out};
-        for (int it = bid; it < 16; it += G) sk_down_item(F, it);
+        for (int it = bid; it < 176; it += G) sk_down_item(F, it);
         BLOCK_SYNC();
         pg8::gemm_phase(F.lds, FF, S, E);
     } else if (ph == 9) { p9_final(F); }
```
